# Kernel tuning notes

Hardware: AMD Instinct MI355X
Metric: run time of the kernel (lower is better)

## Reference

```python
"""Hybrid autoregressive decoder trunk (Hymba-style parallel head groups).

Each of DEPTH layers:
  h = RMSNorm(x)
  one combined input projection h @ w_in, columns partitioned among three head groups:
    A) Mamba-2 SSD (grouped B/C, causal depthwise conv on x/B/C, chunked scan, SiLU gate + gated RMSNorm)
    B) sliding-window (128) grouped-query softmax attention with learned per-head sinks and a
       T5 relative-position bias table shared by all layers, computed in banded 128-query blocks
    C) GLA linear attention with low-rank data-dependent forget gate (chunked), per-head RMSNorm + swish gate
  x = x + concat(A, B, C) @ w_out
  h = RMSNorm(x); x = x + (silu(causal_dwconv3(h @ w_gate)) * (h @ w_up)) @ w_down
Final RMSNorm.
Input x: (BATCH, SEQ, D_MODEL) float32. Output: (BATCH, SEQ, D_MODEL).
"""
import math
import jax
import jax.numpy as jnp
from jax import lax
import numpy as np

D_MODEL = 4096
BATCH = 2
SEQ = 8192
DEPTH = 2

EPS = 1e-6
SSD_W = 2048
SSD_HEAD_DIM = 64
SSD_HEADS = SSD_W // SSD_HEAD_DIM
SSD_GROUPS = 8
SSD_STATE = 128
SSD_CONV = 4
SSD_CHUNK = 128
SSD_CONV_DIM = SSD_W + 2 * SSD_GROUPS * SSD_STATE
SWA_W = 1024
SWA_HEAD_DIM = 64
SWA_HEADS = SWA_W // SWA_HEAD_DIM
SWA_KV_HEADS = 4
WINDOW = 128
REL_BUCKETS = 32
REL_MAX_DIST = 128
GLA_W = 1024
GLA_HEADS = 4
GLA_DV = GLA_W // GLA_HEADS
GLA_DK = GLA_DV // 2
GLA_K_TOT = GLA_HEADS * GLA_DK
GLA_RANK = 16
GLA_TAU = 16.0
GLA_CHUNK = 64
D_MIX = SSD_W + SWA_W + GLA_W
D_FF = 11008
FFN_CONV = 3
SPLIT_SIZES = (SSD_W, SSD_CONV_DIM, SSD_HEADS,
               SWA_W, SWA_KV_HEADS * SWA_HEAD_DIM, SWA_KV_HEADS * SWA_HEAD_DIM,
               GLA_K_TOT, GLA_K_TOT, GLA_W, GLA_W, GLA_RANK)
D_IN = sum(SPLIT_SIZES)


def rmsnorm(x, w):
    xf = x.astype(jnp.float32)
    y = xf * lax.rsqrt(jnp.mean(xf * xf, axis=-1, keepdims=True) + EPS)
    return (y * w.astype(jnp.float32)).astype(x.dtype)


def causal_dwconv(x, w, b):
    K = w.shape[0]
    S = x.shape[1]
    xp = jnp.pad(x, ((0, 0), (K - 1, 0), (0, 0)))
    y = b
    for i in range(K):
        y = y + xp[:, i:i + S] * w[i]
    return y


def t5_bucket(dist):
    max_exact = REL_BUCKETS // 2
    d = jnp.maximum(dist.astype(jnp.float32), 1.0)
    large = max_exact + (jnp.log(d / max_exact) / math.log(REL_MAX_DIST / max_exact)
                         * (REL_BUCKETS - max_exact)).astype(jnp.int32)
    large = jnp.minimum(large, REL_BUCKETS - 1)
    return jnp.where(dist < max_exact, dist, large)


def t5_window_bias(rel_bias):
    qi = jnp.arange(WINDOW)[:, None]
    kj = jnp.arange(2 * WINDOW)[None, :]
    dist = jnp.clip(qi + WINDOW - kj, 0, WINDOW - 1)
    b = rel_bias[t5_bucket(dist)]
    b = jnp.transpose(b, (2, 0, 1))
    return b.reshape(SWA_KV_HEADS, SWA_HEADS // SWA_KV_HEADS, WINDOW, 2 * WINDOW).astype(jnp.float32)


def ssd_chunked(x, dt, A, Bm, Cm):
    b, s, h, p = x.shape
    g, n = Bm.shape[2], Bm.shape[3]
    r = h // g
    L = SSD_CHUNK
    c = s // L
    xd = (x * dt[..., None]).reshape(b, c, L, g, r, p)
    a_cs = jnp.cumsum((dt * A).reshape(b, c, L, g, r), axis=2)
    Bc = Bm.reshape(b, c, L, g, n)
    Cc = Cm.reshape(b, c, L, g, n)
    tril = jnp.tril(jnp.ones((L, L), bool))
    seg = a_cs[:, :, :, None] - a_cs[:, :, None, :]
    decay = jnp.exp(jnp.where(tril[:, :, None, None], seg, -jnp.inf))
    cb = jnp.einsum('bclgn,bcsgn->bclsg', Cc, Bc)
    y_diag = jnp.einsum('bclsgr,bcsgrp->bclgrp', cb[..., None] * decay, xd)
    decay_to_end = jnp.exp(a_cs[:, :, -1:] - a_cs)
    states = jnp.einsum('bcsgn,bcsgrp->bcgrpn', Bc, xd * decay_to_end[..., None])
    chunk_decay = jnp.exp(a_cs[:, :, -1])

    def step(hs, inp):
        st, dec = inp
        return hs * dec[..., None, None] + st, hs

    h0 = jnp.zeros((b, g, r, p, n), jnp.float32)
    _, prev = lax.scan(step, h0, (jnp.moveaxis(states, 1, 0), jnp.moveaxis(chunk_decay, 1, 0)))
    prev = jnp.moveaxis(prev, 0, 1)
    y_off = jnp.einsum('bclgn,bcgrpn->bclgrp', Cc, prev) * jnp.exp(a_cs)[..., None]
    return (y_diag + y_off).reshape(b, s, h, p)


def ssd_mixer(z, xbc, dt_raw, conv_w, conv_b, dt_bias, a_log, d_skip, norm_w):
    Bsz, S, _ = z.shape
    f32 = jnp.float32
    xbc = jax.nn.silu(causal_dwconv(xbc, conv_w, conv_b))
    xs, Bm, Cm = jnp.split(xbc, [SSD_W, SSD_W + SSD_GROUPS * SSD_STATE], axis=-1)
    xs = xs.astype(f32).reshape(Bsz, S, SSD_HEADS, SSD_HEAD_DIM)
    Bm = Bm.astype(f32).reshape(Bsz, S, SSD_GROUPS, SSD_STATE)
    Cm = Cm.astype(f32).reshape(Bsz, S, SSD_GROUPS, SSD_STATE)
    dt = jax.nn.softplus(dt_raw.astype(f32) + dt_bias.astype(f32))
    A = -jnp.exp(a_log.astype(f32))
    y = ssd_chunked(xs, dt, A, Bm, Cm) + xs * d_skip.astype(f32)[:, None]
    y = y.reshape(Bsz, S, SSD_W) * jax.nn.silu(z.astype(f32))
    yg = y.reshape(Bsz, S, SSD_GROUPS, SSD_W // SSD_GROUPS)
    yg = yg * lax.rsqrt(jnp.mean(yg * yg, axis=-1, keepdims=True) + EPS)
    return (yg.reshape(Bsz, S, SSD_W) * norm_w.astype(f32)).astype(z.dtype)


def swa_mixer(q, k, v, sinks, bias, norm_w):
    Bsz, S, _ = q.shape
    W = WINDOW
    nb = S // W
    G = SWA_HEADS // SWA_KV_HEADS
    f32 = jnp.float32
    qb = q.reshape(Bsz, nb, W, SWA_KV_HEADS, G, SWA_HEAD_DIM)
    k = k.reshape(Bsz, S, SWA_KV_HEADS, SWA_HEAD_DIM)
    v = v.reshape(Bsz, S, SWA_KV_HEADS, SWA_HEAD_DIM)

    def band(t):
        prev = jnp.pad(t, ((0, 0), (W, 0), (0, 0), (0, 0)))[:, :S]
        shp = (Bsz, nb, W, SWA_KV_HEADS, SWA_HEAD_DIM)
        return jnp.concatenate([prev.reshape(shp), t.reshape(shp)], axis=2)

    kb, vb = band(k), band(v)
    s = jnp.einsum('bnqhgd,bnkhd->bnhgqk', qb, kb).astype(f32) * (SWA_HEAD_DIM ** -0.5) + bias
    qi = jnp.arange(W)[:, None]
    kj = jnp.arange(2 * W)[None, :]
    dist = qi + W - kj
    valid = (dist >= 0) & (dist < W)
    valid_blk = jnp.where((jnp.arange(nb) == 0)[:, None, None], valid & (kj >= W), valid)
    s = jnp.where(valid_blk[None, :, None, None], s, -jnp.inf)
    sk = sinks.astype(f32).reshape(SWA_KV_HEADS, G)[None, None, :, :, None, None]
    m = jnp.maximum(jnp.max(s, axis=-1, keepdims=True), sk)
    p = jnp.exp(s - m)
    p = p / (jnp.sum(p, axis=-1, keepdims=True) + jnp.exp(sk - m))
    o = jnp.einsum('bnhgqk,bnkhd->bnqhgd', p.astype(v.dtype), vb).reshape(Bsz, S, SWA_W)
    return rmsnorm(o, norm_w)


def gla_mixer(q, k, v, g_out, g_lr, w_gate, b_gate, norm_w):
    Bsz, S, _ = q.shape
    L = GLA_CHUNK
    c = S // L
    f32 = jnp.float32
    log_a = jax.nn.log_sigmoid(g_lr.astype(f32) @ w_gate.astype(f32) + b_gate.astype(f32)) / GLA_TAU
    shp_k = (Bsz, c, L, GLA_HEADS, GLA_DK)
    q = q.astype(f32).reshape(shp_k) * (GLA_DK ** -0.5)
    k = k.astype(f32).reshape(shp_k)
    v = v.astype(f32).reshape(Bsz, c, L, GLA_HEADS, GLA_DV)
    b_cum = jnp.cumsum(log_a.reshape(shp_k), axis=2)
    q_dec = q * jnp.exp(b_cum)
    k_inv = k * jnp.exp(-b_cum)
    causal = jnp.tril(jnp.ones((L, L), bool))
    att = jnp.where(causal, jnp.einsum('bclhk,bcshk->bchls', q_dec, k_inv), 0.0)
    o = jnp.einsum('bchls,bcshv->bclhv', att, v)
    k_end = k * jnp.exp(b_cum[:, :, -1:] - b_cum)
    states = jnp.einsum('bcshk,bcshv->bchkv', k_end, v)
    decay = jnp.exp(b_cum[:, :, -1])

    def step(st_c, inp):
        st, dec = inp
        return st_c * dec[..., None] + st, st_c

    s0 = jnp.zeros((Bsz, GLA_HEADS, GLA_DK, GLA_DV), f32)
    _, prev = lax.scan(step, s0, (jnp.moveaxis(states, 1, 0), jnp.moveaxis(decay, 1, 0)))
    prev = jnp.moveaxis(prev, 0, 1)
    o = o + jnp.einsum('bclhk,bchkv->bclhv', q_dec, prev)
    o = o.reshape(Bsz, S, GLA_HEADS, GLA_DV)
    o = o * lax.rsqrt(jnp.mean(o * o, axis=-1, keepdims=True) + EPS) * norm_w.astype(f32)
    o = o.reshape(Bsz, S, GLA_W) * jax.nn.silu(g_out.astype(f32))
    return o.astype(g_out.dtype)


def setup_inputs(seed: int = 0) -> dict:
    key = jax.random.key(seed)
    ks = jax.random.split(key, 24)
    f32 = jnp.float32
    Ld = DEPTH

    def nrm(k, shape, scale):
        return jax.random.normal(k, shape, f32) * scale

    def gain(k, shape):
        return 1.0 + 0.02 * jax.random.normal(k, shape, f32)

    dt0 = jnp.exp(jax.random.uniform(ks[5], (Ld, SSD_HEADS), f32, math.log(1e-3), math.log(1e-1)))
    dt_bias = dt0 + jnp.log(-jnp.expm1(-dt0))
    a_log = jnp.log(jax.random.uniform(ks[6], (Ld, SSD_HEADS), f32, 1.0, 16.0))
    return {
        "x": nrm(ks[0], (BATCH, SEQ, D_MODEL), 1.0),
        "attn_norm": gain(ks[1], (Ld, D_MODEL)),
        "w_in": nrm(ks[2], (Ld, D_MODEL, D_IN), D_MODEL ** -0.5),
        "ssd_conv_w": nrm(ks[3], (Ld, SSD_CONV, SSD_CONV_DIM), SSD_CONV ** -0.5),
        "ssd_conv_b": nrm(ks[4], (Ld, SSD_CONV_DIM), 0.02),
        "ssd_dt_bias": dt_bias,
        "ssd_a_log": a_log,
        "ssd_d": 1.0 + 0.1 * jax.random.normal(ks[7], (Ld, SSD_HEADS), f32),
        "ssd_norm": gain(ks[8], (Ld, SSD_W)),
        "swa_sinks": nrm(ks[9], (Ld, SWA_HEADS), 1.0),
        "swa_norm": gain(ks[10], (Ld, SWA_W)),
        "gla_w_gate": nrm(ks[11], (Ld, GLA_RANK, GLA_K_TOT), GLA_RANK ** -0.5),
        "gla_b_gate": nrm(ks[12], (Ld, GLA_K_TOT), 0.5),
        "gla_norm": gain(ks[13], (Ld, GLA_DV)),
        "w_out": nrm(ks[14], (Ld, D_MIX, D_MODEL), D_MIX ** -0.5),
        "ffn_norm": gain(ks[15], (Ld, D_MODEL)),
        "w_gate": nrm(ks[16], (Ld, D_MODEL, D_FF), D_MODEL ** -0.5),
        "w_up": nrm(ks[17], (Ld, D_MODEL, D_FF), D_MODEL ** -0.5),
        "ffn_conv_w": nrm(ks[18], (Ld, FFN_CONV, D_FF), FFN_CONV ** -0.5),
        "ffn_conv_b": nrm(ks[19], (Ld, D_FF), 0.02),
        "w_down": nrm(ks[20], (Ld, D_FF, D_MODEL), D_FF ** -0.5),
        "rel_bias": nrm(ks[21], (REL_BUCKETS, SWA_HEADS), 0.5),
        "final_norm": gain(ks[22], (D_MODEL,)),
    }


def reference(x, attn_norm, w_in, ssd_conv_w, ssd_conv_b, ssd_dt_bias, ssd_a_log, ssd_d, ssd_norm,
              swa_sinks, swa_norm, gla_w_gate, gla_b_gate, gla_norm, w_out, ffn_norm, w_gate, w_up,
              ffn_conv_w, ffn_conv_b, w_down, rel_bias, final_norm):
    bias = t5_window_bias(rel_bias)
    split_at = [int(i) for i in np.cumsum(SPLIT_SIZES)[:-1]]
    for l in range(DEPTH):
        h = rmsnorm(x, attn_norm[l])
        proj = h @ w_in[l]
        (z, xbc, dt_raw, sq, sk, sv, gq, gk, gv, gg, glr) = jnp.split(proj, split_at, axis=-1)
        y_a = ssd_mixer(z, xbc, dt_raw, ssd_conv_w[l], ssd_conv_b[l], ssd_dt_bias[l],
                        ssd_a_log[l], ssd_d[l], ssd_norm[l])
        y_b = swa_mixer(sq, sk, sv, swa_sinks[l], bias, swa_norm[l])
        y_c = gla_mixer(gq, gk, gv, gg, glr, gla_w_gate[l], gla_b_gate[l], gla_norm[l])
        x = x + jnp.concatenate([y_a, y_b, y_c], axis=-1) @ w_out[l]
        h = rmsnorm(x, ffn_norm[l])
        gate = causal_dwconv(h @ w_gate[l], ffn_conv_w[l], ffn_conv_b[l])
        x = x + (jax.nn.silu(gate) * (h @ w_up[l])) @ w_down[l]
    return rmsnorm(x, final_norm)
```

## Files before the change

### kernel.hip

```cpp
#include <hip/hip_runtime.h>
#include <cstdio>
#include <cstdint>
namespace pg8 {
#define PG8_LAS __attribute__((address_space(3)))
typedef unsigned short bf16_t;
typedef short bf16x8 __attribute__((ext_vector_type(8)));
typedef float f32x4 __attribute__((ext_vector_type(4)));
typedef unsigned u32x4 __attribute__((ext_vector_type(4)));
constexpr int BM = 256, BK = 64, HALF = 128, HTB = HALF * BK * 2  , STAGE_BYTES = 8 * HTB, NXCD = 8, WGM = 8;

__host__ __device__ __forceinline__ int lds_byte(int r, int c) { const int st = (r >> 4) * 2 + (c >> 5), rr = r & 15, cc = c & 31, ob = rr * 64 + cc * 2; return st * 1024 + (ob ^ (((ob >> 9) & 1) << 5)); }
__host__ __device__ __forceinline__ void stage_rc(int b, int& R, int& C) { const int st = b / 1024, sb = b % 1024, swz = sb ^ (((sb >> 9) & 1) << 5); R = (st >> 1) * 16 + swz / 64; C = (st & 1) * 32 + (swz % 64) / 2; }
__host__ __device__ __forceinline__ int perm32(int rho) { const int n = rho >> 4, i = rho & 15; return 8 * (i >> 2) + 4 * n + (i & 3); }

struct Unit { int pm, pn; };
struct Gemm { const bf16_t* A; const bf16_t* Bt; int M, N, K; };

struct StaticOrder {
    int nM, nN, nwg, G, c;
    __host__ __device__ void init(int M, int N, int G_, int c_) { nM = M / BM; nN = N / BM; nwg = nM * nN; G = G_; c = c_; }
    __host__ __device__ bool next(int i, Unit& u) const {
        const long L = (long)i * G + c; if (L >= nwg) return false;
        int wgid = (int)L; { const int q = nwg / NXCD, r = nwg % NXCD, xcd = wgid % NXCD, off = wgid / NXCD; wgid = (xcd < r ? xcd * (q + 1) : r * (q + 1) + (xcd - r) * q) + off; }
        const int nig = WGM * nN, gid = wgid / nig, fm = gid * WGM, gsz = (nM - fm) < WGM ? (nM - fm) : WGM;
        u.pm = fm + ((wgid % nig) % gsz); u.pn = (wgid % nig) / gsz; return true;
    }
    __device__ __forceinline__ void a_ready(const Unit&) const {}
    __device__ __forceinline__ void done(const Unit&) const {}
};

__device__ __forceinline__ unsigned cvt_pk_bf16(float lo, float hi) { unsigned r; asm volatile("v_cvt_pk_bf16_f32 %0, %1, %2" : "=v"(r) : "v"(lo), "v"(hi)); return r; }

struct EpiBf16 {
    static constexpr bool PERM = true, AFTER_DRAIN = false;
    bf16_t* O; int ldc;
    __device__ __forceinline__ void operator()(const f32x4 (&acc)[2][2][4][2], const Unit& u, int wr, int wc, int fr, int fq) const {
        const int row0 = u.pm * BM + wr * 64 + fr; const int col0 = u.pn * BM + wc * 32 + 8 * fq;
#pragma unroll
        for (int ai = 0; ai < 2; ++ai)
#pragma unroll
            for (int m = 0; m < 4; ++m) { bf16_t* rowp = O + (size_t)(row0 + ai * HALF + m * 16) * ldc + col0;
#pragma unroll
                for (int bj = 0; bj < 2; ++bj) { const f32x4 v0 = acc[ai][bj][m][0], v1 = acc[ai][bj][m][1];
                    u32x4 w; w.x = cvt_pk_bf16(v0[0], v0[1]); w.y = cvt_pk_bf16(v0[2], v0[3]); w.z = cvt_pk_bf16(v1[0], v1[1]); w.w = cvt_pk_bf16(v1[2], v1[3]);
                    *(u32x4*)(rowp + bj * HALF) = w; } }
    }
};
template <int CTRL> __device__ __forceinline__ float dpp_old(float old, float v) { return __int_as_float(__builtin_amdgcn_update_dpp(__float_as_int(old), __float_as_int(v), CTRL, 0xf, 0xf, false)); }
struct EpiGateUp {
    static constexpr bool PERM = true, AFTER_DRAIN = false;
    bf16_t* ACT; const float* cw; const float* cb; float* HTG; float* HTU; float* HBG; int dff;
    __device__ __forceinline__ void operator()(const f32x4 (&acc)[2][2][4][2], const Unit& u, int wr, int wc, int fr, int fq) const {
        const int j0 = u.pn * 128 + wc * 32 + 8 * fq;
        float w0[8], w1[8], w2[8], bb[8];
#pragma unroll
        for (int h = 0; h < 2; ++h) { const f32x4 a = *(const f32x4*)(cw + j0 + 4 * h), b = *(const f32x4*)(cw + dff + j0 + 4 * h), c = *(const f32x4*)(cw + 2 * dff + j0 + 4 * h), d = *(const f32x4*)(cb + j0 + 4 * h);
#pragma unroll
            for (int e = 0; e < 4; ++e) { w0[4 * h + e] = a[e]; w1[4 * h + e] = b[e]; w2[4 * h + e] = c[e]; bb[4 * h + e] = d[e]; } }
#pragma unroll
        for (int ai = 0; ai < 2; ++ai) {
            const int rowb = u.pm * BM + ai * HALF + wr * 64; const size_t blk = (size_t)(rowb >> 6);
#pragma unroll
            for (int m = 0; m < 4; ++m) {
                const int row = rowb + 16 * m + fr; float o[8];
#pragma unroll
                for (int n = 0; n < 2; ++n)
#pragma unroll
                    for (int e = 0; e < 4; ++e) { const int k = 4 * n + e; const float g0 = acc[ai][0][m][n][e], up = acc[ai][1][m][n][e]; const float gp = m > 0 ? acc[ai][0][m > 0 ? m - 1 : 0][n][e] : 0.f;
                        const float g1 = dpp_old<0x111>(dpp_old<0x121>(0.f, gp), g0), g2 = dpp_old<0x112>(dpp_old<0x122>(0.f, gp), g0);
                        const float gc = bb[k] + w0[k] * g2 + w1[k] * g1 + w2[k] * g0; o[k] = gc / (1.f + __expf(-gc)) * up; }
                u32x4 w; w.x = cvt_pk_bf16(o[0], o[1]); w.y = cvt_pk_bf16(o[2], o[3]); w.z = cvt_pk_bf16(o[4], o[5]); w.w = cvt_pk_bf16(o[6], o[7]);
                *(u32x4*)(ACT + (size_t)row * dff + j0) = w;
                if (m == 0 && fr < 2) { float* pg = HTG + (blk * 2 + fr) * dff + j0; float* pu = HTU + (blk * 2 + fr) * dff + j0;
                    *(f32x4*)pg = acc[ai][0][0][0]; *(f32x4*)(pg + 4) = acc[ai][0][0][1]; *(f32x4*)pu = acc[ai][1][0][0]; *(f32x4*)(pu + 4) = acc[ai][1][0][1]; }
                if (m == 3 && fr >= 14) { float* pg = HBG + (blk * 2 + (fr - 14)) * dff + j0; *(f32x4*)pg = acc[ai][0][3][0]; *(f32x4*)(pg + 4) = acc[ai][0][3][1]; }
            }
        }
    }
};
struct EpiRes {
    static constexpr bool PERM = false, AFTER_DRAIN = false;
    const float* base; float* out; int ldc;
    __device__ __forceinline__ void operator()(const f32x4 (&acc)[2][2][4][2], const Unit& u, int wr, int wc, int fr, int fq) const {
        const int row0 = u.pm * BM + wr * 64 + fr, col0 = u.pn * BM + wc * 32 + 4 * fq;
#pragma unroll
        for (int ai = 0; ai < 2; ++ai)
#pragma unroll
            for (int m = 0; m < 4; ++m) { const size_t off = (size_t)(row0 + ai * HALF + m * 16) * ldc + col0;
#pragma unroll
                for (int bj = 0; bj < 2; ++bj)
#pragma unroll
                    for (int n = 0; n < 2; ++n) { const f32x4 bs = *(const f32x4*)(base + off + bj * HALF + n * 16); *(f32x4*)(out + off + bj * HALF + n * 16) = bs + acc[ai][bj][m][n]; } }
    }
};
template <class Epi, class Sched, bool ALIGN_EPI = false, bool SP2 = false>
__device__ __forceinline__ void gemm_phase(PG8_LAS unsigned char* lds, const Gemm g, const Sched& S, const Epi& E) {
    const int tid = threadIdx.x, wid = __builtin_amdgcn_readfirstlane(tid >> 6), lane = tid & 63, wr = wid >> 2, wc = wid & 3, fr = lane & 15, fq = lane >> 4;
    const int K = g.K, nt = K / BK;
    unsigned voffA[2], voffB[2];
#pragma unroll
    for (int i = 0; i < 2; ++i) { int R, C; stage_rc(tid * 16 + i * 8192, R, C); const int Rb = Epi::PERM ? ((R & ~31) + perm32(R & 31)) : R;
        voffA[i] = (unsigned)(R * K + C) * 2u; voffB[i] = (unsigned)(Rb * K + C) * 2u; }
    const size_t kstep = (size_t)(BK * 2);
    const size_t hstep = (size_t)HALF * K * 2;
    const size_t tstep = 2 * hstep;
    const unsigned ldsw = (unsigned)wid * 1024u;
    const int aoff = lds_byte(wr * 64 + fr, fq * 8), boff = lds_byte(wc * 32 + fr, fq * 8);
#define PG8_SA(b, h) (((b) * 2 + (h)) * HTB)
#define PG8_SB(b, h) ((4 + (b) * 2 + (h)) * HTB)
#define PG8_STAGE(bufoff, gbase, voff) do { _Pragma("unroll") for (int _i = 0; _i < 2; ++_i) \
        __builtin_amdgcn_global_load_lds((const unsigned*)((const char*)(gbase) + (voff)[_i]), (PG8_LAS unsigned*)(lds + (bufoff) + ldsw + _i * 8192), 16, 0, 0); } while (0)
#define PG8_LDA(dst, b, h) do { _Pragma("unroll") for (int m = 0; m < 4; ++m) _Pragma("unroll") for (int k = 0; k < 2; ++k) dst[m][k] = *(const PG8_LAS bf16x8*)(lds + PG8_SA(b, h) + aoff + m * 2048 + k * 1024); } while (0)
#define PG8_LDB(dst, b, h) do { _Pragma("unroll") for (int n = 0; n < 2; ++n) _Pragma("unroll") for (int k = 0; k < 2; ++k) dst[n][k] = *(const PG8_LAS bf16x8*)(lds + PG8_SB(b, h) + boff + n * 2048 + k * 1024); } while (0)
#define PG8_MMA(ai, bj, At, Bt) do { __builtin_amdgcn_s_setprio(1); _Pragma("unroll") for (int m = 0; m < 4; ++m) _Pragma("unroll") for (int n = 0; n < 2; ++n) _Pragma("unroll") for (int k = 0; k < 2; ++k) \
        acc[ai][bj][m][n] = __builtin_amdgcn_mfma_f32_16x16x32_bf16(Bt[n][k], At[m][k], acc[ai][bj][m][n], 0, 0, 0); __builtin_amdgcn_s_setprio(0); } while (0)
#define PG8_WAIT_V(n) asm volatile("s_waitcnt vmcnt(" #n ")" ::: "memory")
#define PG8_WAIT_L(n) asm volatile("s_waitcnt lgkmcnt(" #n ")" ::: "memory")
#define PG8_BAR __builtin_amdgcn_s_barrier()
#define PG8_SCHED __builtin_amdgcn_sched_barrier(0)
    Unit cur, nxt; int ui = 0;
    if (!S.next(0, cur)) return;
    f32x4 acc[2][2][4][2];
#pragma unroll
    for (int a = 0; a < 2; ++a)
#pragma unroll
        for (int b = 0; b < 2; ++b)
#pragma unroll
            for (int m = 0; m < 4; ++m)
#pragma unroll
                for (int n = 0; n < 2; ++n) acc[a][b][m][n] = (f32x4){0.f, 0.f, 0.f, 0.f};
    bf16x8 At[4][2], B0[2][2], B1[2][2];
    const char* cA = (const char*)g.A + (size_t)cur.pm * tstep; const char* cB = (const char*)g.Bt + (size_t)cur.pn * tstep;
    S.a_ready(cur);
    if constexpr (SP2) {
        PG8_STAGE(PG8_SB(0, 0), cB, voffB); PG8_STAGE(PG8_SB(0, 1), cB + hstep, voffB); PG8_STAGE(PG8_SA(0, 0), cA, voffA); PG8_STAGE(PG8_SA(0, 1), cA + hstep, voffA);
        if (wr == 1) PG8_BAR;
        PG8_WAIT_V(2); PG8_BAR;
        PG8_STAGE(PG8_SB(1, 0), cB + kstep, voffB); PG8_STAGE(PG8_SA(1, 0), cA + kstep, voffA); PG8_STAGE(PG8_SB(1, 1), cB + hstep + kstep, voffB);
        PG8_WAIT_V(6); PG8_BAR;
    } else {
        PG8_STAGE(PG8_SB(0, 0), cB, voffB); PG8_STAGE(PG8_SA(0, 0), cA, voffA); PG8_STAGE(PG8_SB(0, 1), cB + hstep, voffB); PG8_STAGE(PG8_SA(0, 1), cA + hstep, voffA);
        if (wr == 1) PG8_BAR;
        PG8_WAIT_V(4); PG8_BAR;
        PG8_STAGE(PG8_SB(1, 0), cB + kstep, voffB); PG8_STAGE(PG8_SA(1, 0), cA + kstep, voffA); PG8_STAGE(PG8_SB(1, 1), cB + hstep + kstep, voffB);
        PG8_WAIT_V(6); PG8_BAR;
    }
    for (;;) {
        const bool has_next = S.next(ui + 1, nxt);
        const char* nA = has_next ? (const char*)g.A + (size_t)nxt.pm * tstep : cA; const char* nB = has_next ? (const char*)g.Bt + (size_t)nxt.pn * tstep : cB;
        for (int t = 0; t < nt; t += 2) {
            const bool last = (t == nt - 2);
            const char* a1 = cA + (size_t)(t + 1) * kstep;
            const char* a2 = last ? nA : cA + (size_t)(t + 2) * kstep; const char* b2 = last ? nB : cB + (size_t)(t + 2) * kstep;
            const char* a3 = a2 + kstep; const char* b3 = b2 + kstep;
            if (last && has_next) S.a_ready(nxt);
            if constexpr (SP2) {
            PG8_LDB(B0, 0, 0); PG8_LDB(B1, 0, 1); PG8_SCHED; PG8_LDA(At, 0, 0); PG8_STAGE(PG8_SA(1, 1), a1 + hstep, voffA);
            PG8_WAIT_V(8); PG8_WAIT_L(0); PG8_BAR; PG8_MMA(0, 0, At, B0); PG8_MMA(0, 1, At, B1); PG8_BAR; PG8_SCHED;
            PG8_LDA(At, 0, 1); PG8_STAGE(PG8_SB(0, 0), b2, voffB); PG8_STAGE(PG8_SB(0, 1), b2 + hstep, voffB); PG8_STAGE(PG8_SA(0, 0), a2, voffA);
            PG8_WAIT_V(8); PG8_WAIT_L(0); PG8_BAR; PG8_MMA(1, 0, At, B0); PG8_MMA(1, 1, At, B1); PG8_BAR; PG8_SCHED;
            PG8_LDB(B0, 1, 0); PG8_LDB(B1, 1, 1); PG8_SCHED; PG8_LDA(At, 1, 0); PG8_STAGE(PG8_SA(0, 1), a2 + hstep, voffA);
            PG8_WAIT_V(8); PG8_WAIT_L(0); PG8_BAR; PG8_MMA(0, 0, At, B0); PG8_MMA(0, 1, At, B1); PG8_BAR; PG8_SCHED;
            PG8_LDA(At, 1, 1); PG8_STAGE(PG8_SB(1, 0), b3, voffB); PG8_STAGE(PG8_SB(1, 1), b3 + hstep, voffB); PG8_STAGE(PG8_SA(1, 0), a3, voffA);
            PG8_WAIT_V(8); PG8_WAIT_L(0); PG8_BAR; PG8_MMA(1, 0, At, B0); PG8_MMA(1, 1, At, B1); PG8_BAR; PG8_SCHED;
            } else {
            PG8_LDB(B0, 0, 0); PG8_SCHED; PG8_LDA(At, 0, 0); PG8_STAGE(PG8_SA(1, 1), a1 + hstep, voffA);
            PG8_WAIT_L(8); PG8_BAR; PG8_WAIT_L(0); PG8_MMA(0, 0, At, B0); PG8_BAR; PG8_SCHED;
            PG8_LDB(B1, 0, 1); PG8_STAGE(PG8_SB(0, 0), b2, voffB);
            PG8_BAR; PG8_WAIT_L(0); PG8_MMA(0, 1, At, B1); PG8_BAR;
            PG8_LDA(At, 0, 1); PG8_STAGE(PG8_SA(0, 0), a2, voffA);
            PG8_BAR; PG8_WAIT_L(0); PG8_MMA(1, 0, At, B0); PG8_BAR; PG8_SCHED;
            PG8_STAGE(PG8_SB(0, 1), b2 + hstep, voffB);
            PG8_WAIT_V(6); PG8_BAR; PG8_MMA(1, 1, At, B1); PG8_BAR;
            PG8_LDB(B0, 1, 0); PG8_SCHED; PG8_LDA(At, 1, 0); PG8_STAGE(PG8_SA(0, 1), a2 + hstep, voffA);
            PG8_WAIT_L(8); PG8_BAR; PG8_WAIT_L(0); PG8_MMA(0, 0, At, B0); PG8_BAR; PG8_SCHED;
            PG8_LDB(B1, 1, 1); PG8_STAGE(PG8_SB(1, 0), b3, voffB);
            PG8_BAR; PG8_WAIT_L(0); PG8_MMA(0, 1, At, B1); PG8_BAR;
            PG8_LDA(At, 1, 1); PG8_STAGE(PG8_SA(1, 0), a3, voffA);
            PG8_BAR; PG8_WAIT_L(0); PG8_MMA(1, 0, At, B0); PG8_BAR; PG8_SCHED;
            PG8_STAGE(PG8_SB(1, 1), b3 + hstep, voffB);
            PG8_WAIT_V(6); PG8_BAR; PG8_MMA(1, 1, At, B1); PG8_BAR;
            }
        }
        if constexpr (ALIGN_EPI) { if (wr == 0) PG8_BAR; }
        if constexpr (!Epi::AFTER_DRAIN) { E(acc, cur, wr, wc, fr, fq); S.done(cur); }
        if (!has_next) break;
#pragma unroll
        for (int a = 0; a < 2; ++a)
#pragma unroll
            for (int b = 0; b < 2; ++b)
#pragma unroll
                for (int m = 0; m < 4; ++m)
#pragma unroll
                    for (int n = 0; n < 2; ++n) acc[a][b][m][n] = (f32x4){0.f, 0.f, 0.f, 0.f};
        cur = nxt; cA = nA; cB = nB; ++ui;
        if constexpr (ALIGN_EPI) { if (wr == 1) PG8_BAR; }
    }
    PG8_WAIT_V(0);
    if constexpr (!ALIGN_EPI) { if (wr == 0) PG8_BAR; }
    PG8_BAR;
    if constexpr (Epi::AFTER_DRAIN) { E.fused(acc, cur, wr, wc, fr, fq, lds, wid, lane); S.done(cur); }
#undef PG8_SA
#undef PG8_SB
#undef PG8_STAGE
#undef PG8_LDA
#undef PG8_LDB
#undef PG8_MMA
#undef PG8_WAIT_V
#undef PG8_WAIT_L
#undef PG8_BAR
#undef PG8_SCHED
}
}

constexpr int NWAVES = 8, NTHR = NWAVES * 64;
constexpr int BATCH = 2, SEQ = 8192, M = BATCH * SEQ, DM = 4096, DEPTH = 2;
constexpr int SSD_W = 2048, SSD_H = 32, SSD_CD = 4096;
constexpr int SWA_W = 1024, SWA_H = 16;
constexpr int GLA_W = 1024, GLA_KT = 512;
constexpr int DFF = 11008, DIN = 10800, DINP = 11008, DGU = 2 * DFF;
constexpr float EPS = 1e-6f;
constexpr int C_Z = 0, C_XBC = 2048, C_DT = 6144, C_SQ = 6176, C_SK = 7200, C_SV = 7456, C_GQ = 7712, C_GK = 8224, C_GV = 8736, C_GG = 9760, C_GLR = 10784;
enum { I_X = 0, I_ATTN_NORM, I_W_IN, I_SSD_CONV_W, I_SSD_CONV_B, I_SSD_DT_BIAS, I_SSD_A_LOG, I_SSD_D, I_SSD_NORM, I_SWA_SINKS, I_SWA_NORM, I_GLA_W_GATE, I_GLA_B_GATE, I_GLA_NORM,
       I_W_OUT, I_FFN_NORM, I_W_GATE, I_W_UP, I_FFN_CONV_W, I_FFN_CONV_B, I_W_DOWN, I_REL_BIAS, I_FINAL_NORM, N_IN };

constexpr size_t MiB = 1u << 20;
constexpr size_t WS_CTL = 0, CTL_ZERO_BYTES = 1 * MiB;
constexpr size_t WS_WIN = 1 * MiB;
constexpr size_t WS_WOUT = 87 * MiB;
constexpr size_t WS_WGU = 119 * MiB;
constexpr size_t WS_WDN = 291 * MiB;
constexpr size_t WS_H = 377 * MiB;
constexpr size_t WS_R = 505 * MiB;
constexpr size_t WS_PROJ = WS_R;
constexpr size_t WS_XBC = WS_R + 344 * MiB;
constexpr size_t WS_QD = WS_R + 472 * MiB;
constexpr size_t WS_KI = WS_R + 488 * MiB;
constexpr size_t WS_DT = WS_R + 520 * MiB;
constexpr size_t WS_ACS = WS_R + 522 * MiB;
constexpr size_t WS_DEC = WS_R + 524 * MiB;
constexpr size_t WS_GDEC = WS_R + 525 * MiB;
constexpr size_t WS_ST = WS_R + 528 * MiB;
constexpr size_t WS_PV = WS_R + 656 * MiB;
constexpr size_t WS_GST = WS_R + 720 * MiB;
constexpr size_t WS_GPV = WS_R + 848 * MiB;
constexpr size_t WS_OSWA = WS_R + 912 * MiB;
constexpr size_t WS_Y = WS_R + 976 * MiB;
constexpr size_t WS_ACT = WS_R + 688 * MiB;
constexpr size_t WS_HTG = WS_R + 1032 * MiB, WS_HTU = WS_R + 1054 * MiB, WS_HBG = WS_R + 1076 * MiB;
constexpr size_t WS_END = WS_R + 1104 * MiB;
static_assert(DEPTH == 2 && (size_t)DINP * DM * 2 == 86 * MiB && (size_t)DGU * DM * 2 == 172 * MiB && (size_t)M * DINP * 2 == 344 * MiB , "ws map");
constexpr int CW_BAR = 4096;

constexpr int RING_BYTES = 131072;
constexpr int MISC_OFF = RING_BYTES + 320;
constexpr int LDS_BYTES = 147456;

#define GAS __attribute__((address_space(1)))
#define LAS __attribute__((address_space(3)))
typedef unsigned short bf16;
typedef unsigned v4u __attribute__((ext_vector_type(4)));
typedef unsigned v2u __attribute__((ext_vector_type(2)));
typedef float f32x4 __attribute__((ext_vector_type(4)));
typedef GAS unsigned gu32;
#define RLX_AGENT __ATOMIC_RELAXED, __HIP_MEMORY_SCOPE_AGENT
#define LDS_WAIT() asm volatile("s_waitcnt lgkmcnt(0)" ::: "memory")
__device__ __forceinline__ unsigned f2bf(float f) { unsigned u = __builtin_bit_cast(unsigned, f); return (u + 0x7fffu + ((u >> 16) & 1u)) >> 16; }
__device__ __forceinline__ unsigned pk2(float lo, float hi) { return f2bf(lo) | (f2bf(hi) << 16); }
__device__ __forceinline__ float bflo(unsigned w) { return __uint_as_float(w << 16); }
__device__ __forceinline__ float bfhi(unsigned w) { return __uint_as_float(w & 0xffff0000u); }
__device__ __forceinline__ float bf1(bf16 h) { return __uint_as_float((unsigned)h << 16); }
__device__ __forceinline__ float silu_f(float x) { return x / (1.f + __expf(-x)); }
__device__ __forceinline__ float wave_sum(float v) {
#pragma unroll
    for (int o = 1; o < 64; o <<= 1) v += __shfl_xor(v, o);
    return v;
}
template <int CTRL> __device__ __forceinline__ float dpp_f(float v) { return __int_as_float(__builtin_amdgcn_update_dpp(0, __float_as_int(v), CTRL, 0xf, 0xf, false)); }
__device__ __forceinline__ float row16_sum(float v) { v += dpp_f<0xB1>(v); v += dpp_f<0x4E>(v); v += dpp_f<0x124>(v); v += dpp_f<0x128>(v); return v; }
__device__ __forceinline__ float pair_sum(float v) { return v + dpp_f<0xB1>(v); }
#define XB_TMO      128
#define XB_XCNT(j)  (256  + 64 * (j))
#define XB_XSUB(j)  (1280 + 64 * (j))
#define XB_XGEN(j)  (2304 + 64 * (j))
#define XB_TOP      3328
#define XB_TOPGEN   3392
#define XCD_BAR_WORDS 3456
#define XB_SPIN_CAP (1u << 18)

__device__ __forceinline__ unsigned xb_ld(unsigned* p)              { return __hip_atomic_load(p, __ATOMIC_RELAXED, __HIP_MEMORY_SCOPE_AGENT); }
__device__ __forceinline__ unsigned xb_add(unsigned* p, unsigned v) { return __hip_atomic_fetch_add(p, v, __ATOMIC_RELAXED, __HIP_MEMORY_SCOPE_AGENT); }
__device__ __forceinline__ unsigned xb_xcc_id() { return (unsigned)__builtin_amdgcn_s_getreg((3 << 11) | 20) & 0xFu; }
#define XB_SPIN(cond, bar) do { unsigned _sp = 0; while (cond) { __builtin_amdgcn_s_sleep(1); \
    if ((++_sp & 255u) == 0u) { if (xb_ld(&(bar)[XB_TMO])) break; if (_sp > XB_SPIN_CAP) { atomicAdd(&(bar)[XB_TMO], 1u); break; } } } } while (0)

struct XcdBarrier {
    unsigned* bar; unsigned x;
    volatile LAS unsigned* st;
};

__device__ __forceinline__ XcdBarrier xcd_barrier_post(unsigned* bar, volatile LAS unsigned* st) {
    XcdBarrier b; b.bar = bar; b.x = xb_xcc_id(); b.st = st;
    if (threadIdx.x == 0) (void)xb_add(&bar[XB_XCNT(b.x)], 1u);
    return b;
}
__device__ __forceinline__ void xcd_barrier_complete(unsigned* bar, unsigned x, unsigned& nloc, unsigned& nx) {
    const unsigned G = gridDim.x * gridDim.y * gridDim.z;
    unsigned sum, cnt, mine, sp = 0u;
    for (;;) {
        sum = 0u; cnt = 0u; mine = 0u;
#pragma unroll
        for (unsigned j = 0; j < 16; ++j) { const unsigned c = xb_ld(&bar[XB_XCNT(j)]); sum += c; cnt += (c > 0u) ? 1u : 0u; mine = (j == x) ? c : mine; }
        if (sum == G) break;
        __builtin_amdgcn_s_sleep(1);
        if ((++sp & 255u) == 0u) { if (xb_ld(&bar[XB_TMO])) break; if (sp > XB_SPIN_CAP) { atomicAdd(&bar[XB_TMO], 1u); break; } }
    }
    nloc = mine > 0u ? mine : 1u; nx = cnt > 0u ? cnt : 1u;
}

__device__ __forceinline__ void xcd_barrier(const XcdBarrier& b) {
    asm volatile("s_waitcnt vmcnt(0)" ::: "memory");
    __syncthreads();
    if (threadIdx.x == 0) {
        unsigned* bar = b.bar;
        __builtin_amdgcn_s_waitcnt(0);
        unsigned nloc = b.st[0], nx = b.st[1];
        if (nloc == 0u) { xcd_barrier_complete(bar, b.x, nloc, nx); b.st[0] = nloc; b.st[1] = nx; }
        const unsigned old = xb_add(&bar[XB_XSUB(b.x)], 1u);
        const unsigned gen = old / nloc;
        if (old + 1u == (gen + 1u) * nloc) {
            __builtin_amdgcn_fence(__ATOMIC_RELEASE, "agent");
            asm volatile("s_waitcnt vmcnt(0)" ::: "memory");
            const unsigned og = xb_add(&bar[XB_TOP], 1u);
            const unsigned tg = og / nx;
            if (og + 1u == (tg + 1u) * nx) xb_add(&bar[XB_TOPGEN], 1u);
            else XB_SPIN(xb_ld(&bar[XB_TOPGEN]) == tg, bar);
            __builtin_amdgcn_fence(__ATOMIC_ACQUIRE, "agent");
            xb_add(&bar[XB_XGEN(b.x)], 1u);
            asm volatile("s_waitcnt vmcnt(0)" ::: "memory");
        } else {
            XB_SPIN(xb_ld(&bar[XB_XGEN(b.x)]) == gen, bar);
            __builtin_amdgcn_fence(__ATOMIC_ACQUIRE, "agent");
            asm volatile("s_waitcnt vmcnt(0)" ::: "memory");
        }
    }
    __syncthreads();
}

struct Args { const float* in[N_IN]; float* out; unsigned char* ws; int ph_lo, ph_hi, li, pad; };
struct Ctx {
    LAS unsigned char* lds;
    int tid, lane, wave, G, bid;
    const float* const* in; float* out; unsigned char* ws;
};
__device__ const unsigned char T5_BUCKET[128] = {0, 1, 2, 3, 4, 5, 6, 7, 8, 9, 10, 11, 12, 13, 14, 15, 16, 16, 16, 17, 17, 18, 18, 18, 19, 19, 19, 20, 20, 20, 20, 21, 21, 21, 21, 22, 22, 22, 22, 22, 23, 23, 23, 23, 23, 23, 24, 24, 24, 24, 24, 24, 25, 25, 25, 25, 25, 25, 25, 26, 26, 26, 26, 26, 26, 26, 26, 27, 27, 27, 27, 27, 27, 27, 27, 27, 27, 28, 28, 28, 28, 28, 28, 28, 28, 28, 28, 29, 29, 29, 29, 29, 29, 29, 29, 29, 29, 29, 29, 30, 30, 30, 30, 30, 30, 30, 30, 30, 30, 30, 30, 30, 30, 31, 31, 31, 31, 31, 31, 31, 31, 31, 31, 31, 31, 31, 31, 31};

struct TItem { const float* src; bf16* dst; int N, K, nvalid; };
__device__ __forceinline__ TItem titem_decode(Ctx& C, int l, int it) {
    constexpr int I_IN = 64 * 344, I_OUT = 64 * 128, I_G = 64 * 344;
    TItem t; int r = it, kb, nb;
    if (r < I_IN) { kb = r / 344; nb = r % 344; t.N = DIN; t.K = DM; t.src = C.in[I_W_IN] + (size_t)l * DM * DIN; t.dst = (bf16*)(C.ws + WS_WIN) + (size_t)(32 * nb) * DM; }
    else if ((r -= I_IN) < I_OUT) { kb = r / 128; nb = r % 128; t.N = DM; t.K = DM; t.src = C.in[I_W_OUT] + (size_t)l * DM * DM; t.dst = (bf16*)(C.ws + WS_WOUT) + (size_t)(32 * nb) * DM; }
    else if ((r -= I_OUT) < I_G) { kb = r / 344; nb = r % 344; t.N = DFF; t.K = DM; t.src = C.in[I_W_GATE] + (size_t)l * DM * DFF; t.dst = (bf16*)(C.ws + WS_WGU) + (size_t)(256 * (nb >> 2) + 32 * (nb & 3)) * DM; }
    else if ((r -= I_G) < I_G) { kb = r / 344; nb = r % 344; t.N = DFF; t.K = DM; t.src = C.in[I_W_UP] + (size_t)l * DM * DFF; t.dst = (bf16*)(C.ws + WS_WGU) + (size_t)(256 * (nb >> 2) + 128 + 32 * (nb & 3)) * DM; }
    else { r -= I_G; kb = r / 128; nb = r % 128; t.N = DM; t.K = DFF; t.src = C.in[I_W_DOWN] + (size_t)l * DFF * DM; t.dst = (bf16*)(C.ws + WS_WDN) + (size_t)(32 * nb) * DFF; }
    t.src += (size_t)(64 * kb) * t.N + 32 * nb; t.dst += 64 * kb;
    const int rem = t.N - 32 * nb; t.nvalid = rem >= 32 ? 32 : (rem > 0 ? rem : 0);
    return t;
}
__device__ __forceinline__ void titem_load(const TItem& t, float (&v)[32], int lane) {
    const bool nv = (lane & 31) < t.nvalid; const float* p = t.src + (size_t)(lane >> 5) * t.N + (lane & 31);
#pragma unroll
    for (int i = 0; i < 32; ++i) v[i] = nv ? p[(size_t)(2 * i) * t.N] : 0.f;
}
__device__ __forceinline__ void titem_store(const TItem& t, const float (&v)[32], LAS float* scr, int lane) {
#pragma unroll
    for (int i = 0; i < 32; ++i) scr[(2 * i + (lane >> 5)) * 33 + (lane & 31)] = v[i];
    LDS_WAIT(); asm volatile("" ::: "memory");
    const int c = lane & 7;
#pragma unroll
    for (int j = 0; j < 4; ++j) { const int n = (lane >> 3) + 8 * j; const LAS float* s = scr + (8 * c) * 33 + n;
        v4u o; o.x = pk2(s[0 * 33], s[1 * 33]); o.y = pk2(s[2 * 33], s[3 * 33]); o.z = pk2(s[4 * 33], s[5 * 33]); o.w = pk2(s[6 * 33], s[7 * 33]);
        *(GAS v4u*)(t.dst + (size_t)n * t.K + 8 * c) = o; }
    LDS_WAIT(); asm volatile("" ::: "memory");
}
__device__ __forceinline__ void convert_weights(Ctx& C, int l) {
    LAS float* scr = (LAS float*)(C.lds + C.wave * 16384);
    const int gw = C.bid * NWAVES + C.wave, NGW = C.G * NWAVES;
    constexpr int NITEMS = 64 * 344 * 3 + 64 * 128 + 172 * 128;
    int it = gw; if (it >= NITEMS) return;
    TItem cur = titem_decode(C, l, it); float va[32], vb[32];
    titem_load(cur, va, C.lane);
    for (;;) {
        int nx = it + NGW; TItem tn = cur; const bool hn = nx < NITEMS;
        if (hn) { tn = titem_decode(C, l, nx); titem_load(tn, vb, C.lane); }
        titem_store(cur, va, scr, C.lane);
        if (!hn) break;
        nx += NGW; const bool hn2 = nx < NITEMS; TItem t2 = tn;
        if (hn2) { t2 = titem_decode(C, l, nx); titem_load(t2, va, C.lane); }
        titem_store(tn, vb, scr, C.lane);
        if (!hn2) break;
        cur = t2; it = nx;
    }
}
__device__ __forceinline__ void rmsnorm_row_bf16(const float* xrow, const float* w, bf16* orow, int lane) {
    const GAS f32x4* xr = (const GAS f32x4*)xrow + lane; const GAS f32x4* wr = (const GAS f32x4*)w + lane;
    f32x4 v[16]; float ss = 0.f;
#pragma unroll
    for (int j = 0; j < 16; ++j) { v[j] = xr[64 * j]; ss += (v[j].x * v[j].x + v[j].y * v[j].y) + (v[j].z * v[j].z + v[j].w * v[j].w); }
    const float rstd = 1.f / sqrtf(wave_sum(ss) * (1.f / DM) + EPS);
    GAS v2u* o8 = (GAS v2u*)orow + lane;
#pragma unroll
    for (int j = 0; j < 16; ++j) { const f32x4 g = wr[64 * j]; v2u o; o.x = pk2(v[j].x * rstd * g.x, v[j].y * rstd * g.y); o.y = pk2(v[j].z * rstd * g.z, v[j].w * rstd * g.w); o8[64 * j] = o; }
}
__device__ __forceinline__ void rmsnorm_phase(Ctx& C, const float* X, const float* w, bf16* H) {
    const int gw = C.bid * NWAVES + C.wave, NGW = C.G * NWAVES;
    for (int m = gw; m < M; m += NGW) rmsnorm_row_bf16(X + (size_t)m * DM, w, H + (size_t)m * DM, C.lane);
}
__device__ __forceinline__ void final_norm_phase(Ctx& C, float* X, const float* w) {
    const int gw = C.bid * NWAVES + C.wave, NGW = C.G * NWAVES;
    for (int m = gw; m < M; m += NGW) {
        GAS f32x4* xr = (GAS f32x4*)(X + (size_t)m * DM) + C.lane; const GAS f32x4* wr = (const GAS f32x4*)w + C.lane;
        f32x4 v[16]; float ss = 0.f;
#pragma unroll
        for (int j = 0; j < 16; ++j) { v[j] = xr[64 * j]; ss += (v[j].x * v[j].x + v[j].y * v[j].y) + (v[j].z * v[j].z + v[j].w * v[j].w); }
        const float rstd = 1.f / sqrtf(wave_sum(ss) * (1.f / DM) + EPS);
#pragma unroll
        for (int j = 0; j < 16; ++j) { const f32x4 g = wr[64 * j]; xr[64 * j] = v[j] * rstd * g; }
    }
}

typedef short bf16x8 __attribute__((ext_vector_type(8)));
typedef short s16x4 __attribute__((ext_vector_type(4)));
__device__ __forceinline__ f32x4 mfma16(bf16x8 a, bf16x8 b, f32x4 c) { return __builtin_amdgcn_mfma_f32_16x16x32_bf16(a, b, c, 0, 0, 0); }
__device__ __forceinline__ bf16x8 pack8(f32x4 lo, f32x4 hi) { v4u w; w.x = pg8::cvt_pk_bf16(lo.x, lo.y); w.y = pg8::cvt_pk_bf16(lo.z, lo.w); w.z = pg8::cvt_pk_bf16(hi.x, hi.y); w.w = pg8::cvt_pk_bf16(hi.z, hi.w); return __builtin_bit_cast(bf16x8, w); }
__device__ __forceinline__ bf16x8 gfrag(const bf16* Mx, size_t ld, int row0, int k0, int lane) { return *(const GAS bf16x8*)(Mx + (size_t)(row0 + (lane & 15)) * ld + k0 + 8 * (lane >> 4)); }
__device__ __forceinline__ bf16x8 trfrag(const LAS unsigned char* img, int stride, int r0, int r1, int col0, int lane) {
    const int q = (lane & 15) >> 2, p = lane & 3;
    const s16x4 a = __builtin_amdgcn_ds_read_tr16_b64_v4i16((LAS s16x4*)(img + (r0 + q) * stride + (col0 + 4 * p) * 2));
    const s16x4 b = __builtin_amdgcn_ds_read_tr16_b64_v4i16((LAS s16x4*)(img + (r1 + q) * stride + (col0 + 4 * p) * 2));
    return __builtin_shufflevector(a, b, 0, 1, 2, 3, 4, 5, 6, 7);
}
__device__ __forceinline__ float xsum4(float v) { v += __shfl_xor(v, 16); v += __shfl_xor(v, 32); return v; }
__device__ __forceinline__ float xmax4(float v) { v = fmaxf(v, __shfl_xor(v, 16)); v = fmaxf(v, __shfl_xor(v, 32)); return v; }

constexpr int SWA_VSTRIDE = 144;
constexpr int SWA_V_BYTES = 192 * SWA_VSTRIDE;
__device__ __forceinline__ void swa_unit_mfma(Ctx& C, int l, int unit) {
    const int b = unit >> 7, qb = unit & 127, q0 = qb * 64;
    const int tid = C.tid, lane = C.lane, w = C.wave, c = lane & 15, hq = lane >> 4;
    LAS unsigned char* Vimg = C.lds;
    LAS float* tb = (LAS float*)(C.lds + 30720);
    LAS float* ssqx = (LAS float*)(C.lds + 30720 + 12288);
    const bf16* PROJ = (const bf16*)(C.ws + WS_PROJ); float* OSWA = (float*)(C.ws + WS_OSWA); bf16* Y = (bf16*)(C.ws + WS_Y);
    const bf16* Pb = PROJ + (size_t)b * SEQ * DINP;
    __syncthreads();
    for (int i = tid; i < 16 * 192; i += NTHR) { const int hd = i / 192, x = i % 192, dist = x - 32; tb[i] = (dist >= 0 && dist < 128) ? C.in[I_REL_BIAS][T5_BUCKET[dist] * SWA_H + hd] : 0.f; }
    if (tid < 16 * 9) *(LAS v4u*)(Vimg + (192 + tid / 9) * SWA_VSTRIDE + 16 * (tid % 9)) = (v4u){0u, 0u, 0u, 0u};
    const int g = w >> 1, qhalf = w & 1;
    float ssq0 = 0.f, ssq1 = 0.f;
    for (int kvh = 0; kvh < 4; ++kvh) {
        const int head = kvh * 4 + g;
        __syncthreads();
#pragma unroll
        for (int it = 0; it < 3; ++it) { const int idx = tid + NTHR * it, j = idx >> 3, cg = idx & 7; int s = q0 - 128 + j; s = s < 0 ? 0 : s;
            const v4u v = *(const GAS v4u*)(Pb + (size_t)s * DINP + C_SV + kvh * 64 + 8 * cg); *(LAS v4u*)(Vimg + j * SWA_VSTRIDE + 16 * cg) = v; }
        __syncthreads();
        const float sink = C.in[I_SWA_SINKS][l * SWA_H + head];
#pragma nounroll
        for (int qt = 0; qt < 2; ++qt) {
            const int j0 = 32 * qhalf + 16 * qt;
            const bf16x8 qf0 = gfrag(Pb + C_SQ + head * 64, DINP, q0 + j0, 0, lane), qf1 = gfrag(Pb + C_SQ + head * 64, DINP, q0 + j0, 32, lane);
            f32x4 sacc[10];
#pragma unroll
            for (int kt = 0; kt < 10; ++kt) {
                int srow = q0 - 128 + j0 + 16 * kt + c; srow = srow < 0 ? 0 : srow; srow = srow > q0 + 63 ? q0 + 63 : srow;
                const bf16* kp = Pb + (size_t)srow * DINP + C_SK + kvh * 64 + 8 * hq;
                const bf16x8 k0 = *(const GAS bf16x8*)kp, k1 = *(const GAS bf16x8*)(kp + 32);
                f32x4 a = (f32x4){0.f, 0.f, 0.f, 0.f}; a = mfma16(k0, qf0, a); a = mfma16(k1, qf1, a); sacc[kt] = a;
            }
            float mx = sink;
#pragma unroll
            for (int kt = 0; kt < 10; ++kt)
#pragma unroll
                for (int r = 0; r < 4; ++r) { const int dist = c + 128 - 16 * kt - 4 * hq - r; const int s = q0 - 128 + j0 + 16 * kt + 4 * hq + r;
                    const bool valid = (dist >= 0) && (dist < 128) && (s >= 0);
                    const float sc = valid ? sacc[kt][r] * 0.125f + tb[head * 192 + dist + 32] : -1e30f;
                    sacc[kt][r] = sc; mx = fmaxf(mx, sc); }
            mx = xmax4(mx); float sum = 0.f;
#pragma unroll
            for (int kt = 0; kt < 10; ++kt)
#pragma unroll
                for (int r = 0; r < 4; ++r) { const float p = __expf(sacc[kt][r] - mx); sacc[kt][r] = p; sum += p; }
            sum = xsum4(sum); const float inv = 1.f / (sum + __expf(sink - mx));
            f32x4 oacc[4];
#pragma unroll
            for (int dt = 0; dt < 4; ++dt) oacc[dt] = (f32x4){0.f, 0.f, 0.f, 0.f};
#pragma unroll
            for (int ks = 0; ks < 5; ++ks) { const bf16x8 pf = pack8(sacc[2 * ks], sacc[2 * ks + 1]);
#pragma unroll
                for (int dt = 0; dt < 4; ++dt) oacc[dt] = mfma16(trfrag(Vimg, SWA_VSTRIDE, j0 + 32 * ks + 4 * hq, j0 + 32 * ks + 16 + 4 * hq, 16 * dt, lane), pf, oacc[dt]); }
            float sq = 0.f; float* op = OSWA + (size_t)(b * SEQ + q0 + j0 + c) * SWA_W + head * 64 + 4 * hq;
#pragma unroll
            for (int dt = 0; dt < 4; ++dt) { const f32x4 o = oacc[dt] * inv; sq += (o.x * o.x + o.y * o.y) + (o.z * o.z + o.w * o.w); *(GAS f32x4*)(op + 16 * dt) = o; }
            if (qt == 0) ssq0 += sq; else ssq1 += sq;
        }
    }
    ssq0 = xsum4(ssq0); ssq1 = xsum4(ssq1);
    if (hq == 0) { ssqx[w * 32 + c] = ssq0; ssqx[w * 32 + 16 + c] = ssq1; }
    asm volatile("s_waitcnt vmcnt(0)" ::: "memory");
    __syncthreads();
    const float* swa_norm = C.in[I_SWA_NORM] + (size_t)l * SWA_W;
#pragma nounroll
    for (int qt = 0; qt < 2; ++qt) { const int qi = 16 * qt + c;
        const float tot = ssqx[(qhalf + 0) * 32 + qi] + ssqx[(qhalf + 2) * 32 + qi] + ssqx[(qhalf + 4) * 32 + qi] + ssqx[(qhalf + 6) * 32 + qi];
        const float rstd = 1.f / sqrtf(tot * (1.f / 1024.f) + EPS);
        const size_t row = (size_t)(b * SEQ + q0 + 32 * qhalf + qi);
#pragma unroll
        for (int kvh = 0; kvh < 4; ++kvh)
#pragma unroll
            for (int dt = 0; dt < 4; ++dt) { const int col = (kvh * 4 + g) * 64 + 16 * dt + 4 * hq; const f32x4 o = *(const GAS f32x4*)(OSWA + row * SWA_W + col); const f32x4 gn = *(const GAS f32x4*)(swa_norm + col);
                v2u ow; ow.x = pk2(o.x * rstd * gn.x, o.y * rstd * gn.y); ow.y = pk2(o.z * rstd * gn.z, o.w * rstd * gn.w); *(GAS v2u*)(Y + row * DM + 2048 + col) = ow; } }
}

constexpr int N_SWA_UNITS = BATCH * (SEQ / 64);

constexpr int SSD_L = 128, SSD_NC = SEQ / SSD_L, GLA_L = 64, GLA_NC = SEQ / GLA_L;
constexpr int N_SSD_CU = BATCH * SSD_NC * 8, N_GLA_CU = BATCH * GLA_NC * 4;
constexpr int XI_STRIDE = 528, BI_STRIDE = 272;

__device__ __forceinline__ void prep_phase(Ctx& C, int l) {
    const bf16* PROJ = (const bf16*)(C.ws + WS_PROJ); bf16* XBC = (bf16*)(C.ws + WS_XBC);
    const int tid = C.tid, lane = C.lane;
    { const int gw = C.bid * NWAVES + C.wave;
      if ((gw & 15) == 0 && (gw >> 4) < BATCH * SSD_NC && lane < SSD_H) {
          const int bc = gw >> 4; const size_t row0 = (size_t)bc * SSD_L;
          float* DT = (float*)(C.ws + WS_DT); float* ACS = (float*)(C.ws + WS_ACS); float* DEC = (float*)(C.ws + WS_DEC);
          const float dtb = C.in[I_SSD_DT_BIAS][l * SSD_H + lane], Ah = -expf(C.in[I_SSD_A_LOG][l * SSD_H + lane]);
          float cs = 0.f;
#pragma unroll 8
          for (int s = 0; s < SSD_L; ++s) { const float xr = bf1(PROJ[(row0 + s) * DINP + C_DT + lane]) + dtb; const float dt = xr > 20.f ? xr : log1pf(expf(xr)); cs += dt * Ah;
              DT[(row0 + s) * SSD_H + lane] = dt; ACS[(row0 + s) * SSD_H + lane] = cs; }
          DEC[bc * SSD_H + lane] = expf(cs);
      } }
    { const float* conv_w = C.in[I_SSD_CONV_W] + (size_t)l * 4 * SSD_CD; const float* conv_b = C.in[I_SSD_CONV_B] + (size_t)l * SSD_CD;
      constexpr int NIT = (M / 16) * 512;
      for (int it = C.bid * NTHR + tid; it < NIT; it += C.G * NTHR) {
          const int cg = it & 511, rb = it >> 9, c0 = 8 * cg, t0 = 16 * rb;
          float wv[4][8], bb[8];
#pragma unroll
          for (int i = 0; i < 4; ++i) { const f32x4 a = *(const GAS f32x4*)(conv_w + i * SSD_CD + c0), b2 = *(const GAS f32x4*)(conv_w + i * SSD_CD + c0 + 4);
              wv[i][0] = a.x; wv[i][1] = a.y; wv[i][2] = a.z; wv[i][3] = a.w; wv[i][4] = b2.x; wv[i][5] = b2.y; wv[i][6] = b2.z; wv[i][7] = b2.w; }
          { const f32x4 a = *(const GAS f32x4*)(conv_b + c0), b2 = *(const GAS f32x4*)(conv_b + c0 + 4); bb[0] = a.x; bb[1] = a.y; bb[2] = a.z; bb[3] = a.w; bb[4] = b2.x; bb[5] = b2.y; bb[6] = b2.z; bb[7] = b2.w; }
          float x0[8], x1[8], x2[8];
          const bool first = (t0 % SEQ) == 0;
          { v4u r0 = (v4u){0u, 0u, 0u, 0u}, r1 = r0, r2 = r0;
            if (!first) { r0 = *(const GAS v4u*)(PROJ + (size_t)(t0 - 3) * DINP + C_XBC + c0); r1 = *(const GAS v4u*)(PROJ + (size_t)(t0 - 2) * DINP + C_XBC + c0); r2 = *(const GAS v4u*)(PROJ + (size_t)(t0 - 1) * DINP + C_XBC + c0); }
            x0[0] = bflo(r0.x); x0[1] = bfhi(r0.x); x0[2] = bflo(r0.y); x0[3] = bfhi(r0.y); x0[4] = bflo(r0.z); x0[5] = bfhi(r0.z); x0[6] = bflo(r0.w); x0[7] = bfhi(r0.w);
            x1[0] = bflo(r1.x); x1[1] = bfhi(r1.x); x1[2] = bflo(r1.y); x1[3] = bfhi(r1.y); x1[4] = bflo(r1.z); x1[5] = bfhi(r1.z); x1[6] = bflo(r1.w); x1[7] = bfhi(r1.w);
            x2[0] = bflo(r2.x); x2[1] = bfhi(r2.x); x2[2] = bflo(r2.y); x2[3] = bfhi(r2.y); x2[4] = bflo(r2.z); x2[5] = bfhi(r2.z); x2[6] = bflo(r2.w); x2[7] = bfhi(r2.w); }
#pragma unroll 4
          for (int r = 0; r < 16; ++r) {
              const v4u rw = *(const GAS v4u*)(PROJ + (size_t)(t0 + r) * DINP + C_XBC + c0);
              float x3[8], o[8];
              x3[0] = bflo(rw.x); x3[1] = bfhi(rw.x); x3[2] = bflo(rw.y); x3[3] = bfhi(rw.y); x3[4] = bflo(rw.z); x3[5] = bfhi(rw.z); x3[6] = bflo(rw.w); x3[7] = bfhi(rw.w);
#pragma unroll
              for (int e = 0; e < 8; ++e) { const float a = bb[e] + wv[0][e] * x0[e] + wv[1][e] * x1[e] + wv[2][e] * x2[e] + wv[3][e] * x3[e]; o[e] = silu_f(a); x0[e] = x1[e]; x1[e] = x2[e]; x2[e] = x3[e]; }
              v4u ow; ow.x = pk2(o[0], o[1]); ow.y = pk2(o[2], o[3]); ow.z = pk2(o[4], o[5]); ow.w = pk2(o[6], o[7]);
              *(GAS v4u*)(XBC + (size_t)(t0 + r) * SSD_CD + c0) = ow;
          }
      } }
    { LAS float* glr = (LAS float*)C.lds;
      bf16* QD = (bf16*)(C.ws + WS_QD); bf16* KI = (bf16*)(C.ws + WS_KI); float* GDEC = (float*)(C.ws + WS_GDEC);
      const float* w_gate = C.in[I_GLA_W_GATE] + (size_t)l * 16 * GLA_KT; const float bgv = C.in[I_GLA_B_GATE][l * GLA_KT + tid];
      float wg[16];
#pragma unroll
      for (int r = 0; r < 16; ++r) wg[r] = w_gate[r * GLA_KT + tid];
      for (int ck = C.bid; ck < BATCH * GLA_NC; ck += C.G) {
          const size_t row0 = (size_t)ck * GLA_L;
          __syncthreads();
          if (tid < 128) { const int t = tid >> 1, hf = tid & 1; const v4u r = *(const GAS v4u*)(PROJ + (row0 + t) * DINP + C_GLR + 8 * hf);
              *(LAS f32x4*)(glr + t * 16 + 8 * hf) = (f32x4){bflo(r.x), bfhi(r.x), bflo(r.y), bfhi(r.y)}; *(LAS f32x4*)(glr + t * 16 + 8 * hf + 4) = (f32x4){bflo(r.z), bfhi(r.z), bflo(r.w), bfhi(r.w)}; }
          __syncthreads();
          float cum = 0.f;
#pragma unroll 8
          for (int t = 0; t < GLA_L; ++t) {
              const float qv = bf1(PROJ[(row0 + t) * DINP + C_GQ + tid]), kv = bf1(PROJ[(row0 + t) * DINP + C_GK + tid]);
              float z = bgv;
#pragma unroll
              for (int r4 = 0; r4 < 4; ++r4) { const f32x4 gv = *(const LAS f32x4*)(glr + t * 16 + 4 * r4); z += gv.x * wg[4 * r4] + gv.y * wg[4 * r4 + 1] + gv.z * wg[4 * r4 + 2] + gv.w * wg[4 * r4 + 3]; }
              const float ls = fminf(z, 0.f) - log1pf(expf(-fabsf(z))); cum += ls * 0.0625f;
              const float e = expf(cum);
              QD[(row0 + t) * GLA_KT + tid] = (bf16)f2bf(qv * 0.08838834764831845f * e); KI[(row0 + t) * GLA_KT + tid] = (bf16)f2bf(kv / e);
          }
          GDEC[(size_t)ck * GLA_KT + tid] = expf(cum);
      } }
}

__device__ __forceinline__ void gla_c1_unit(Ctx& C, int unit) {
    const int h = unit & 3, ck = unit >> 2; const size_t row0 = (size_t)ck * GLA_L;
    const int tid = C.tid, lane = C.lane, w = C.wave, c = lane & 15, hq = lane >> 4;
    LAS unsigned char* KEimg = C.lds; LAS unsigned char* Vimg = C.lds + 64 * BI_STRIDE;
    const bf16* PROJ = (const bf16*)(C.ws + WS_PROJ); const bf16* KI = (const bf16*)(C.ws + WS_KI); const float* GDEC = (const float*)(C.ws + WS_GDEC); float* GST = (float*)(C.ws + WS_GST);
    __syncthreads();
    { const int cg = tid & 15; const f32x4 d0 = *(const GAS f32x4*)(GDEC + (size_t)ck * GLA_KT + h * 128 + 8 * cg), d1 = *(const GAS f32x4*)(GDEC + (size_t)ck * GLA_KT + h * 128 + 8 * cg + 4);
#pragma unroll
      for (int it = 0; it < 2; ++it) { const int t = (tid + NTHR * it) >> 4; const v4u r = *(const GAS v4u*)(KI + (row0 + t) * GLA_KT + h * 128 + 8 * cg);
          v4u o; o.x = pk2(bflo(r.x) * d0.x, bfhi(r.x) * d0.y); o.y = pk2(bflo(r.y) * d0.z, bfhi(r.y) * d0.w); o.z = pk2(bflo(r.z) * d1.x, bfhi(r.z) * d1.y); o.w = pk2(bflo(r.w) * d1.z, bfhi(r.w) * d1.w);
          *(LAS v4u*)(KEimg + t * BI_STRIDE + 16 * cg) = o; } }
#pragma unroll
    for (int it = 0; it < 4; ++it) { const int idx = tid + NTHR * it, t = idx >> 5, cg = idx & 31; *(LAS v4u*)(Vimg + t * XI_STRIDE + 16 * cg) = *(const GAS v4u*)(PROJ + (row0 + t) * DINP + C_GV + h * 256 + 8 * cg); }
    __syncthreads();
    f32x4 acc[16];
#pragma unroll
    for (int nt = 0; nt < 16; ++nt) acc[nt] = (f32x4){0.f, 0.f, 0.f, 0.f};
#pragma unroll
    for (int ks = 0; ks < 2; ++ks) { const bf16x8 af = trfrag(KEimg, BI_STRIDE, 32 * ks + 8 * hq, 32 * ks + 8 * hq + 4, 16 * w, lane);
#pragma unroll
        for (int nt = 0; nt < 16; ++nt) acc[nt] = mfma16(af, trfrag(Vimg, XI_STRIDE, 32 * ks + 8 * hq, 32 * ks + 8 * hq + 4, 16 * nt, lane), acc[nt]); }
    float* gp = GST + (size_t)unit * 32768 + 16 * w + 4 * hq;
#pragma unroll
    for (int nt = 0; nt < 16; ++nt) *(GAS f32x4*)(gp + (size_t)(16 * nt + c) * 128) = acc[nt];
}

__device__ __forceinline__ void scan_phase(Ctx& C) {
    const float* GST = (const float*)(C.ws + WS_GST); bf16* GPV = (bf16*)(C.ws + WS_GPV); const float* GDEC = (const float*)(C.ws + WS_GDEC);
    const float* ST = (const float*)(C.ws + WS_ST); bf16* PV = (bf16*)(C.ws + WS_PV); const float* DEC = (const float*)(C.ws + WS_DEC);
    constexpr int N_G = BATCH * 4 * 256 * 32, N_S = BATCH * SSD_H * 64 * 32;
    for (int it = C.bid * NTHR + C.tid; it < N_G + N_S; it += C.G * NTHR) {
        if (it < N_S) {
            const int n4 = it & 31, p = (it >> 5) & 63, h = (it >> 11) & 31, b = it >> 16;
            f32x4 run = (f32x4){0.f, 0.f, 0.f, 0.f};
#pragma unroll 8
            for (int c = 0; c < SSD_NC; ++c) { const size_t u = (size_t)(b * SSD_NC + c) * SSD_H + h; const size_t off = u * 8192 + p * 128 + 4 * n4;
                const f32x4 x = *(const GAS f32x4*)(ST + off); const float d = DEC[u];
                v2u o; o.x = pk2(run.x, run.y); o.y = pk2(run.z, run.w); *(GAS v2u*)(PV + off) = o;
                run = run * d + x; }
        } else {
            const int i2 = it - N_S; const int k4 = i2 & 31, v = (i2 >> 5) & 255, h = (i2 >> 13) & 3, b = i2 >> 15;
            f32x4 run = (f32x4){0.f, 0.f, 0.f, 0.f};
#pragma unroll 8
            for (int c = 0; c < GLA_NC; ++c) { const size_t ck = (size_t)(b * GLA_NC + c); const size_t off = (ck * 4 + h) * 32768 + v * 128 + 4 * k4;
                const f32x4 x = *(const GAS f32x4*)(GST + off); const f32x4 d = *(const GAS f32x4*)(GDEC + ck * GLA_KT + h * 128 + 4 * k4);
                v2u o; o.x = pk2(run.x, run.y); o.y = pk2(run.z, run.w); *(GAS v2u*)(GPV + off) = o;
                run = run * d + x; }
        }
    }
}

__device__ __forceinline__ void gla_c3_unit(Ctx& C, int l, int unit) {
    const int h = unit & 3, ck = unit >> 2; const size_t row0 = (size_t)ck * GLA_L;
    const int tid = C.tid, lane = C.lane, w = C.wave, c = lane & 15, hq = lane >> 4;
    LAS unsigned char* Vimg = C.lds; LAS float* xch = (LAS float*)(C.lds + 64 * XI_STRIDE);
    const bf16* PROJ = (const bf16*)(C.ws + WS_PROJ); const bf16* QD = (const bf16*)(C.ws + WS_QD); const bf16* KI = (const bf16*)(C.ws + WS_KI); const bf16* GPV = (const bf16*)(C.ws + WS_GPV); bf16* Y = (bf16*)(C.ws + WS_Y);
    __syncthreads();
#pragma unroll
    for (int it = 0; it < 4; ++it) { const int idx = tid + NTHR * it, t = idx >> 5, cg = idx & 31; *(LAS v4u*)(Vimg + t * XI_STRIDE + 16 * cg) = *(const GAS v4u*)(PROJ + (row0 + t) * DINP + C_GV + h * 256 + 8 * cg); }
    const int lt = w >> 1, vh = w & 1;
    bf16x8 qf[4];
#pragma unroll
    for (int ks = 0; ks < 4; ++ks) qf[ks] = gfrag(QD + row0 * GLA_KT + h * 128, GLA_KT, 16 * lt, 32 * ks, lane);
    f32x4 att[4];
#pragma unroll
    for (int st = 0; st < 4; ++st) { f32x4 a = (f32x4){0.f, 0.f, 0.f, 0.f};
        if (st <= lt) {
#pragma unroll
            for (int ks = 0; ks < 4; ++ks) a = mfma16(gfrag(KI + row0 * GLA_KT + h * 128, GLA_KT, 16 * st, 32 * ks, lane), qf[ks], a);
#pragma unroll
            for (int r = 0; r < 4; ++r) if (16 * st + 4 * hq + r > 16 * lt + c) a[r] = 0.f;
        }
        att[st] = a; }
    __syncthreads();
    f32x4 oacc[8];
#pragma unroll
    for (int vt = 0; vt < 8; ++vt) oacc[vt] = (f32x4){0.f, 0.f, 0.f, 0.f};
    const bf16* gpv = GPV + (size_t)unit * 32768;
#pragma unroll
    for (int ks = 0; ks < 4; ++ks)
#pragma unroll
        for (int vt = 0; vt < 8; ++vt) oacc[vt] = mfma16(gfrag(gpv, 128, 16 * (8 * vh + vt), 32 * ks, lane), qf[ks], oacc[vt]);
#pragma unroll
    for (int ks2 = 0; ks2 < 2; ++ks2) { const bf16x8 pf = pack8(att[2 * ks2], att[2 * ks2 + 1]);
#pragma unroll
        for (int vt = 0; vt < 8; ++vt) oacc[vt] = mfma16(trfrag(Vimg, XI_STRIDE, 32 * ks2 + 4 * hq, 32 * ks2 + 16 + 4 * hq, 16 * (8 * vh + vt), lane), pf, oacc[vt]); }
    float ssq = 0.f;
#pragma unroll
    for (int vt = 0; vt < 8; ++vt) ssq += (oacc[vt].x * oacc[vt].x + oacc[vt].y * oacc[vt].y) + (oacc[vt].z * oacc[vt].z + oacc[vt].w * oacc[vt].w);
    ssq = xsum4(ssq);
    if (hq == 0) xch[w * 16 + c] = ssq;
    __syncthreads();
    const float rstd = 1.f / sqrtf((xch[w * 16 + c] + xch[(w ^ 1) * 16 + c]) * (1.f / 256.f) + EPS);
    const float* gla_norm = C.in[I_GLA_NORM] + (size_t)l * 256;
    const size_t row = row0 + 16 * lt + c;
#pragma unroll
    for (int vt = 0; vt < 8; ++vt) { const int v0 = 16 * (8 * vh + vt) + 4 * hq; const f32x4 gn = *(const GAS f32x4*)(gla_norm + v0); const v2u gg = *(const GAS v2u*)(PROJ + row * DINP + C_GG + h * 256 + v0);
        const f32x4 o = oacc[vt]; v2u ow; ow.x = pk2(o.x * rstd * gn.x * silu_f(bflo(gg.x)), o.y * rstd * gn.y * silu_f(bfhi(gg.x))); ow.y = pk2(o.z * rstd * gn.z * silu_f(bflo(gg.y)), o.w * rstd * gn.w * silu_f(bfhi(gg.y)));
        *(GAS v2u*)(Y + row * DM + 3072 + h * 256 + v0) = ow; }
}

__device__ __forceinline__ void ssd_c1_unit(Ctx& C, int unit) {
    const int g = unit & 7, bc = unit >> 3; const size_t row0 = (size_t)bc * SSD_L;
    const int tid = C.tid, lane = C.lane, w = C.wave, c = lane & 15, hq = lane >> 4;
    LAS float* acs = (LAS float*)C.lds; LAS float* dts = acs + 512;
    LAS unsigned char* XWimg = C.lds + 4096; LAS unsigned char* Bimg = C.lds + 4096 + 128 * XI_STRIDE;
    const bf16* XBC = (const bf16*)(C.ws + WS_XBC); const float* DT = (const float*)(C.ws + WS_DT); const float* ACS = (const float*)(C.ws + WS_ACS); float* ST = (float*)(C.ws + WS_ST);
    __syncthreads();
    { const int t = tid >> 2, hh = tid & 3; acs[tid] = ACS[(row0 + t) * SSD_H + 4 * g + hh]; dts[tid] = DT[(row0 + t) * SSD_H + 4 * g + hh]; }
    __syncthreads();
#pragma unroll
    for (int it = 0; it < 8; ++it) { const int idx = tid + NTHR * it, t = idx >> 5, cg = idx & 31, hh = cg >> 3; const float wgt = __expf(acs[127 * 4 + hh] - acs[t * 4 + hh]) * dts[t * 4 + hh];
        const v4u r = *(const GAS v4u*)(XBC + (row0 + t) * SSD_CD + g * 256 + 8 * cg);
        v4u o; o.x = pk2(bflo(r.x) * wgt, bfhi(r.x) * wgt); o.y = pk2(bflo(r.y) * wgt, bfhi(r.y) * wgt); o.z = pk2(bflo(r.z) * wgt, bfhi(r.z) * wgt); o.w = pk2(bflo(r.w) * wgt, bfhi(r.w) * wgt);
        *(LAS v4u*)(XWimg + t * XI_STRIDE + 16 * cg) = o; }
#pragma unroll
    for (int it = 0; it < 4; ++it) { const int idx = tid + NTHR * it, t = idx >> 4, cg = idx & 15; *(LAS v4u*)(Bimg + t * BI_STRIDE + 16 * cg) = *(const GAS v4u*)(XBC + (row0 + t) * SSD_CD + 2048 + g * 128 + 8 * cg); }
    __syncthreads();
    const int hh = w >> 1, ph = w & 1;
    f32x4 acc[8][2];
#pragma unroll
    for (int mt = 0; mt < 8; ++mt) { acc[mt][0] = (f32x4){0.f, 0.f, 0.f, 0.f}; acc[mt][1] = (f32x4){0.f, 0.f, 0.f, 0.f}; }
#pragma unroll
    for (int ks = 0; ks < 4; ++ks) { const int r0 = 32 * ks + 8 * hq;
        const bf16x8 x0 = trfrag(XWimg, XI_STRIDE, r0, r0 + 4, hh * 64 + 32 * ph, lane), x1 = trfrag(XWimg, XI_STRIDE, r0, r0 + 4, hh * 64 + 32 * ph + 16, lane);
#pragma unroll
        for (int mt = 0; mt < 8; ++mt) { const bf16x8 bf = trfrag(Bimg, BI_STRIDE, r0, r0 + 4, 16 * mt, lane); acc[mt][0] = mfma16(bf, x0, acc[mt][0]); acc[mt][1] = mfma16(bf, x1, acc[mt][1]); } }
    float* sp = ST + ((size_t)bc * SSD_H + 4 * g + hh) * 8192 + 4 * hq;
#pragma unroll
    for (int mt = 0; mt < 8; ++mt)
#pragma unroll
        for (int pt = 0; pt < 2; ++pt) *(GAS f32x4*)(sp + (size_t)(32 * ph + 16 * pt + c) * 128 + 16 * mt) = acc[mt][pt];
}

__device__ __forceinline__ void ssd_c3_unit(Ctx& C, int l, int unit) {
    const int g = unit & 7, bc = unit >> 3; const size_t row0 = (size_t)bc * SSD_L;
    const int tid = C.tid, lane = C.lane, w = C.wave, c = lane & 15, hq = lane >> 4;
    LAS float* acs = (LAS float*)C.lds; LAS float* dts = acs + 512;
    LAS unsigned char* Ximg = C.lds + 4096;
    const bf16* PROJ = (const bf16*)(C.ws + WS_PROJ); const bf16* XBC = (const bf16*)(C.ws + WS_XBC); const float* DT = (const float*)(C.ws + WS_DT); const float* ACS = (const float*)(C.ws + WS_ACS);
    const bf16* PV = (const bf16*)(C.ws + WS_PV); bf16* Y = (bf16*)(C.ws + WS_Y);
    __syncthreads();
    { const int t = tid >> 2, hh = tid & 3; acs[tid] = ACS[(row0 + t) * SSD_H + 4 * g + hh]; dts[tid] = DT[(row0 + t) * SSD_H + 4 * g + hh]; }
#pragma unroll
    for (int it = 0; it < 8; ++it) { const int idx = tid + NTHR * it, t = idx >> 5, cg = idx & 31; *(LAS v4u*)(Ximg + t * XI_STRIDE + 16 * cg) = *(const GAS v4u*)(XBC + (row0 + t) * SSD_CD + g * 256 + 8 * cg); }
    bf16x8 cf[4];
#pragma unroll
    for (int ks = 0; ks < 4; ++ks) cf[ks] = gfrag(XBC + row0 * SSD_CD + 3072 + g * 128, SSD_CD, 16 * w, 32 * ks, lane);
    f32x4 cb[8];
#pragma unroll
    for (int st = 0; st < 8; ++st) { f32x4 a = (f32x4){0.f, 0.f, 0.f, 0.f};
        if (st <= w) {
#pragma unroll
            for (int ks = 0; ks < 4; ++ks) a = mfma16(gfrag(XBC + row0 * SSD_CD + 2048 + g * 128, SSD_CD, 16 * st, 32 * ks, lane), cf[ks], a);
        }
        cb[st] = a; }
    __syncthreads();
    const int tl = 16 * w + c; const size_t row = row0 + tl;
    float* YT = (float*)(C.ws + WS_ST) + row * SSD_W + g * 256;
    float ssq = 0.f;
#pragma nounroll
    for (int hh = 0; hh < 4; ++hh) {
        const float acs_l = acs[tl * 4 + hh], el = __expf(acs_l);
        const bf16* pv = PV + ((size_t)bc * SSD_H + 4 * g + hh) * 8192;
        f32x4 ya[4];
#pragma unroll
        for (int pt = 0; pt < 4; ++pt) ya[pt] = (f32x4){0.f, 0.f, 0.f, 0.f};
#pragma unroll
        for (int ks = 0; ks < 4; ++ks)
#pragma unroll
            for (int pt = 0; pt < 4; ++pt) ya[pt] = mfma16(gfrag(pv, 128, 16 * pt, 32 * ks, lane), cf[ks], ya[pt]);
#pragma unroll
        for (int pt = 0; pt < 4; ++pt) ya[pt] = ya[pt] * el;
#pragma unroll
        for (int ks2 = 0; ks2 < 4; ++ks2) {
            if (2 * ks2 <= w) {
                f32x4 lm[2];
#pragma unroll
                for (int t2 = 0; t2 < 2; ++t2)
#pragma unroll
                    for (int r = 0; r < 4; ++r) { const int s = 32 * ks2 + 16 * t2 + 4 * hq + r; const float d = fminf(acs_l - acs[s * 4 + hh], 0.f);
                        lm[t2][r] = (s <= tl) ? cb[2 * ks2 + t2][r] * __expf(d) * dts[s * 4 + hh] : 0.f; }
                const bf16x8 pf = pack8(lm[0], lm[1]);
#pragma unroll
                for (int pt = 0; pt < 4; ++pt) ya[pt] = mfma16(trfrag(Ximg, XI_STRIDE, 32 * ks2 + 4 * hq, 32 * ks2 + 16 + 4 * hq, hh * 64 + 16 * pt, lane), pf, ya[pt]);
            }
        }
        const float Dh = C.in[I_SSD_D][l * SSD_H + 4 * g + hh];
#pragma unroll
        for (int pt = 0; pt < 4; ++pt) { const int col = hh * 64 + 16 * pt + 4 * hq; const v2u xw = *(const LAS v2u*)(Ximg + tl * XI_STRIDE + col * 2); const v2u zz = *(const GAS v2u*)(PROJ + row * DINP + C_Z + g * 256 + col);
            f32x4 v; v.x = (ya[pt].x + Dh * bflo(xw.x)) * silu_f(bflo(zz.x)); v.y = (ya[pt].y + Dh * bfhi(xw.x)) * silu_f(bfhi(zz.x)); v.z = (ya[pt].z + Dh * bflo(xw.y)) * silu_f(bflo(zz.y)); v.w = (ya[pt].w + Dh * bfhi(xw.y)) * silu_f(bfhi(zz.y));
            *(GAS f32x4*)(YT + col) = v; ssq += (v.x * v.x + v.y * v.y) + (v.z * v.z + v.w * v.w); }
    }
    ssq = xsum4(ssq);
    const float rstd = 1.f / sqrtf(ssq * (1.f / 256.f) + EPS);
    const float* ssd_norm = C.in[I_SSD_NORM] + (size_t)l * SSD_W + g * 256;
    asm volatile("s_waitcnt vmcnt(0)" ::: "memory");
#pragma unroll 4
    for (int i = 0; i < 16; ++i) { const int col = 16 * i + 4 * hq; const f32x4 gn = *(const GAS f32x4*)(ssd_norm + col); const f32x4 v = *(const GAS f32x4*)(YT + col);
        v2u ow; ow.x = pk2(v.x * rstd * gn.x, v.y * rstd * gn.y); ow.y = pk2(v.z * rstd * gn.z, v.w * rstd * gn.w); *(GAS v2u*)(Y + row * DM + g * 256 + col) = ow; }
}

__device__ __forceinline__ void mix_c1_phase(Ctx& C, int l) {
    for (int u = C.bid; u < N_SSD_CU; u += C.G) ssd_c1_unit(C, u);
    for (int u = C.bid; u < N_GLA_CU; u += C.G) gla_c1_unit(C, u);
    for (int u = C.bid; u < N_SWA_UNITS; u += C.G) swa_unit_mfma(C, l, u);
}
__device__ __forceinline__ void mix_c3_phase(Ctx& C, int l) {
    for (int u = C.bid; u < N_SSD_CU; u += C.G) ssd_c3_unit(C, l, u);
    for (int u = C.bid; u < N_GLA_CU; u += C.G) gla_c3_unit(C, l, u);
}

__device__ __forceinline__ void act_fixup_phase(Ctx& C, int l) {
    bf16* ACT = (bf16*)(C.ws + WS_ACT); const float* HTG = (const float*)(C.ws + WS_HTG); const float* HTU = (const float*)(C.ws + WS_HTU); const float* HBG = (const float*)(C.ws + WS_HBG);
    const float* cw = C.in[I_FFN_CONV_W] + (size_t)l * 3 * DFF; const float* cb = C.in[I_FFN_CONV_B] + (size_t)l * DFF;
    constexpr int NC4 = DFF / 4, NIT = (M / 64) * 2 * NC4;
    for (int it = C.bid * NTHR + C.tid; it < NIT; it += C.G * NTHR) {
        const int c4 = it % NC4, ri = it / NC4, i = ri & 1, blk = ri >> 1, c0 = 4 * c4; const bool first = (blk % (SEQ / 64)) == 0;
        const f32x4 z4 = (f32x4){0.f, 0.f, 0.f, 0.f};
        const f32x4 g0 = *(const GAS f32x4*)(HTG + ((size_t)blk * 2 + i) * DFF + c0), up = *(const GAS f32x4*)(HTU + ((size_t)blk * 2 + i) * DFF + c0);
        const f32x4 pb1 = first ? z4 : *(const GAS f32x4*)(HBG + ((size_t)(blk - 1) * 2 + 1) * DFF + c0), pb0 = first ? z4 : *(const GAS f32x4*)(HBG + ((size_t)(blk - 1) * 2 + 0) * DFF + c0);
        const f32x4 g1 = i ? *(const GAS f32x4*)(HTG + ((size_t)blk * 2 + 0) * DFF + c0) : pb1, g2 = i ? pb1 : pb0;
        const f32x4 w0 = *(const GAS f32x4*)(cw + c0), w1 = *(const GAS f32x4*)(cw + DFF + c0), w2 = *(const GAS f32x4*)(cw + 2 * DFF + c0), bb = *(const GAS f32x4*)(cb + c0);
        f32x4 o;
#pragma unroll
        for (int e = 0; e < 4; ++e) { const float gc = bb[e] + w0[e] * g2[e] + w1[e] * g1[e] + w2[e] * g0[e]; o[e] = silu_f(gc) * up[e]; }
        v2u ow; ow.x = pk2(o.x, o.y); ow.y = pk2(o.z, o.w); *(GAS v2u*)(ACT + (size_t)(64 * blk + i) * DFF + c0) = ow;
    }
}

constexpr int PH_PER_LAYER = 11, PH_FINAL = DEPTH * PH_PER_LAYER, N_PHASES = PH_FINAL + 1;
#ifndef MK_ONE_LAUNCH
#define MK_ONE_LAUNCH 1
#endif
__global__ void __launch_bounds__(NTHR, 2) fwd_kernel(Args args) {
    extern __shared__ __attribute__((aligned(16))) unsigned char lds[];
    Ctx C;
    C.lds = (LAS unsigned char*)lds;
    C.tid = threadIdx.x; C.lane = C.tid & 63; C.wave = __builtin_amdgcn_readfirstlane(C.tid >> 6);
    C.G = gridDim.x; C.bid = blockIdx.x;
    C.in = args.in; C.out = args.out; C.ws = args.ws;
    volatile LAS unsigned* MISC = (volatile LAS unsigned*)(C.lds + MISC_OFF);
    for (int u = C.tid; u < (LDS_BYTES - RING_BYTES) / 4; u += NTHR) ((LAS unsigned*)(C.lds + RING_BYTES))[u] = 0u;
    __syncthreads();
    gu32* ctl = (gu32*)(args.ws + WS_CTL);
    XcdBarrier bar = xcd_barrier_post((unsigned*)(ctl + CW_BAR) + args.li * XCD_BAR_WORDS, MISC + 8);
    const int lo = args.ph_lo, hi = args.ph_hi;
#define IN(k) (lo <= (k) && (k) < hi)
#define SEAM(k) do { if (IN(k) && IN((k) + 1)) xcd_barrier(bar); } while (0)
    float* xres = args.out;
    bf16* H = (bf16*)(args.ws + WS_H);
#define LAYER_BODY(l) do { \
        const int pb = l * PH_PER_LAYER; \
        const float* xin = (l == 0) ? args.in[I_X] : (const float*)xres; \
        if (IN(pb + 0)) { convert_weights(C, l); rmsnorm_phase(C, xin, args.in[I_ATTN_NORM] + (size_t)l * DM, H); } \
        SEAM(pb + 0); \
        if (IN(pb + 1)) { \
            pg8::Gemm g{H, (const bf16*)(args.ws + WS_WIN), M, DINP, DM}; pg8::StaticOrder S; S.init(M, DINP, C.G, C.bid); \
            pg8::EpiBf16 E{(bf16*)(args.ws + WS_PROJ), DINP}; \
            pg8::gemm_phase<pg8::EpiBf16, pg8::StaticOrder, true, true>(C.lds, g, S, E); \
        } \
        SEAM(pb + 1); \
        if (IN(pb + 2)) prep_phase(C, l); \
        SEAM(pb + 2); \
        if (IN(pb + 3)) mix_c1_phase(C, l); \
        SEAM(pb + 3); \
        if (IN(pb + 4)) scan_phase(C); \
        SEAM(pb + 4); \
        if (IN(pb + 5)) mix_c3_phase(C, l); \
        SEAM(pb + 5); \
        if (IN(pb + 6)) { \
            pg8::Gemm g{(const bf16*)(args.ws + WS_Y), (const bf16*)(args.ws + WS_WOUT), M, DM, DM}; pg8::StaticOrder S; S.init(M, DM, C.G, C.bid); \
            pg8::EpiRes E{xin, xres, DM}; \
            pg8::gemm_phase<pg8::EpiRes, pg8::StaticOrder, true, true>(C.lds, g, S, E); \
        } \
        SEAM(pb + 6); \
        if (IN(pb + 7)) rmsnorm_phase(C, xres, args.in[I_FFN_NORM] + (size_t)l * DM, H); \
        SEAM(pb + 7); \
        if (IN(pb + 8)) { \
            pg8::Gemm g{H, (const bf16*)(args.ws + WS_WGU), M, DGU, DM}; pg8::StaticOrder S; S.init(M, DGU, C.G, C.bid); \
            pg8::EpiGateUp E{(bf16*)(args.ws + WS_ACT), args.in[I_FFN_CONV_W] + (size_t)l * 3 * DFF, args.in[I_FFN_CONV_B] + (size_t)l * DFF, (float*)(args.ws + WS_HTG), (float*)(args.ws + WS_HTU), (float*)(args.ws + WS_HBG), DFF}; \
            pg8::gemm_phase<pg8::EpiGateUp, pg8::StaticOrder, true, true>(C.lds, g, S, E); \
        } \
        SEAM(pb + 8); \
        if (IN(pb + 9)) act_fixup_phase(C, l); \
        SEAM(pb + 9); \
        if (IN(pb + 10)) { \
            pg8::Gemm g{(const bf16*)(args.ws + WS_ACT), (const bf16*)(args.ws + WS_WDN), M, DM, DFF}; pg8::StaticOrder S; S.init(M, DM, C.G, C.bid); \
            pg8::EpiRes E{xres, xres, DM}; \
            pg8::gemm_phase<pg8::EpiRes, pg8::StaticOrder, true, true>(C.lds, g, S, E); \
        } \
        SEAM(pb + 10); \
     \
    } while (0)
    LAYER_BODY(0);
    LAYER_BODY(1);
#undef LAYER_BODY
    if (IN(PH_FINAL)) final_norm_phase(C, xres, args.in[I_FINAL_NORM]);
#undef IN
#undef SEAM
}

extern "C" void kernel_launch(void* const* d_in, const int* in_sizes, int n_in, void* d_out, int out_size, void* d_ws, size_t ws_size, hipStream_t stream) {
    static int grid = 0;
    if (grid == 0) {
        if (n_in != N_IN || out_size != M * DM || ws_size < WS_END) { fprintf(stderr, "kernel_launch: unexpected shapes (n_in %d, out %d, ws %zu < %zu)\n", n_in, out_size, ws_size, (size_t)WS_END); grid = -1; return; }
        int dev = 0, cus = 0, per_cu = 0;
        if (hipGetDevice(&dev) != hipSuccess || hipDeviceGetAttribute(&cus, hipDeviceAttributeMultiprocessorCount, dev) != hipSuccess) { grid = -1; return; }
        if (hipFuncSetAttribute((const void*)fwd_kernel, hipFuncAttributeMaxDynamicSharedMemorySize, LDS_BYTES) != hipSuccess) { fprintf(stderr, "kernel_launch: hipFuncSetAttribute failed\n"); grid = -1; return; }
        if (hipOccupancyMaxActiveBlocksPerMultiprocessor(&per_cu, (const void*)fwd_kernel, NTHR, LDS_BYTES) != hipSuccess || per_cu < 1) { fprintf(stderr, "kernel_launch: occupancy query says %d\n", per_cu); (void)hipGetLastError(); grid = -1; return; }
        grid = cus;
    }
    if (grid < 0) return;
    if (hipMemsetAsync((char*)d_ws + WS_CTL, 0, CTL_ZERO_BYTES, stream) != hipSuccess) return;
    Args a{};
    for (int i = 0; i < N_IN; ++i) a.in[i] = (const float*)d_in[i];
    a.out = (float*)d_out; a.ws = (unsigned char*)d_ws; a.pad = 0;
#if MK_ONE_LAUNCH
    a.ph_lo = 0; a.ph_hi = N_PHASES; a.li = 0;
    hipLaunchKernelGGL(fwd_kernel, dim3(grid), dim3(NTHR), LDS_BYTES, stream, a);
#else
    for (int p = 0; p < N_PHASES; ++p) { a.ph_lo = p; a.ph_hi = p + 1; a.li = p;
        hipLaunchKernelGGL(fwd_kernel, dim3(grid), dim3(NTHR), LDS_BYTES, stream, a); }
#endif
}
```

Measured before the change: 12.64 ms.

## Restructure weight conversion tiles, store scan states in bf16, stage PV/GPV in LDS

Weight fp32→bf16 conversion now works on 128x128 tiles per workgroup with vectorized f32x4 loads and a shared LDS transpose, replacing the per-wave 64x32 items. SSD and GLA chunk states (ST, GST) are written and read as bf16 instead of fp32, halving scan-phase traffic at some precision cost. The c3 units preload PV/GPV state tiles into LDS along with the gate and z values, instead of gathering MFMA fragments from global memory. GLA decay uses fast __expf/__logf intrinsics. MISC_OFF is moved to the end of LDS so the freed space can hold these tiles.

```diff
diff --git a/kernel.hip b/kernel.hip
--- a/kernel.hip
+++ b/kernel.hip
@@ -253,7 +253,7 @@
 constexpr int CW_BAR = 4096;
 
 constexpr int RING_BYTES = 131072;
-constexpr int MISC_OFF = RING_BYTES + 320;
+constexpr int MISC_OFF = 147456 - 256;
 constexpr int LDS_BYTES = 147456;
 
 #define GAS __attribute__((address_space(1)))
@@ -356,52 +356,55 @@
 __device__ const unsigned char T5_BUCKET[128] = {0, 1, 2, 3, 4, 5, 6, 7, 8, 9, 10, 11, 12, 13, 14, 15, 16, 16, 16, 17, 17, 18, 18, 18, 19, 19, 19, 20, 20, 20, 20, 21, 21, 21, 21, 22, 22, 22, 22, 22, 23, 23, 23, 23, 23, 23, 24, 24, 24, 24, 24, 24, 25, 25, 25, 25, 25, 25, 25, 26, 26, 26, 26, 26, 26, 26, 26, 27, 27, 27, 27, 27, 27, 27, 27, 27, 27, 28, 28, 28, 28, 28, 28, 28, 28, 28, 28, 29, 29, 29, 29, 29, 29, 29, 29, 29, 29, 29, 29, 30, 30, 30, 30, 30, 30, 30, 30, 30, 30, 30, 30, 30, 30, 31, 31, 31, 31, 31, 31, 31, 31, 31, 31, 31, 31, 31, 31, 31};
 
 struct TItem { const float* src; bf16* dst; int N, K, nvalid; };
+constexpr int CV_NITEMS = 32 * 86 * 3 + 32 * 32 + 86 * 32;
 __device__ __forceinline__ TItem titem_decode(Ctx& C, int l, int it) {
-    constexpr int I_IN = 64 * 344, I_OUT = 64 * 128, I_G = 64 * 344;
+    constexpr int I_IN = 32 * 86, I_OUT = 32 * 32, I_G = 32 * 86;
     TItem t; int r = it, kb, nb;
-    if (r < I_IN) { kb = r / 344; nb = r % 344; t.N = DIN; t.K = DM; t.src = C.in[I_W_IN] + (size_t)l * DM * DIN; t.dst = (bf16*)(C.ws + WS_WIN) + (size_t)(32 * nb) * DM; }
-    else if ((r -= I_IN) < I_OUT) { kb = r / 128; nb = r % 128; t.N = DM; t.K = DM; t.src = C.in[I_W_OUT] + (size_t)l * DM * DM; t.dst = (bf16*)(C.ws + WS_WOUT) + (size_t)(32 * nb) * DM; }
-    else if ((r -= I_OUT) < I_G) { kb = r / 344; nb = r % 344; t.N = DFF; t.K = DM; t.src = C.in[I_W_GATE] + (size_t)l * DM * DFF; t.dst = (bf16*)(C.ws + WS_WGU) + (size_t)(256 * (nb >> 2) + 32 * (nb & 3)) * DM; }
-    else if ((r -= I_G) < I_G) { kb = r / 344; nb = r % 344; t.N = DFF; t.K = DM; t.src = C.in[I_W_UP] + (size_t)l * DM * DFF; t.dst = (bf16*)(C.ws + WS_WGU) + (size_t)(256 * (nb >> 2) + 128 + 32 * (nb & 3)) * DM; }
-    else { r -= I_G; kb = r / 128; nb = r % 128; t.N = DM; t.K = DFF; t.src = C.in[I_W_DOWN] + (size_t)l * DFF * DM; t.dst = (bf16*)(C.ws + WS_WDN) + (size_t)(32 * nb) * DFF; }
-    t.src += (size_t)(64 * kb) * t.N + 32 * nb; t.dst += 64 * kb;
-    const int rem = t.N - 32 * nb; t.nvalid = rem >= 32 ? 32 : (rem > 0 ? rem : 0);
+    if (r < I_IN) { kb = r / 86; nb = r % 86; t.N = DIN; t.K = DM; t.src = C.in[I_W_IN] + (size_t)l * DM * DIN; t.dst = (bf16*)(C.ws + WS_WIN) + (size_t)(128 * nb) * DM; }
+    else if ((r -= I_IN) < I_OUT) { kb = r / 32; nb = r % 32; t.N = DM; t.K = DM; t.src = C.in[I_W_OUT] + (size_t)l * DM * DM; t.dst = (bf16*)(C.ws + WS_WOUT) + (size_t)(128 * nb) * DM; }
+    else if ((r -= I_OUT) < I_G) { kb = r / 86; nb = r % 86; t.N = DFF; t.K = DM; t.src = C.in[I_W_GATE] + (size_t)l * DM * DFF; t.dst = (bf16*)(C.ws + WS_WGU) + (size_t)(256 * nb) * DM; }
+    else if ((r -= I_G) < I_G) { kb = r / 86; nb = r % 86; t.N = DFF; t.K = DM; t.src = C.in[I_W_UP] + (size_t)l * DM * DFF; t.dst = (bf16*)(C.ws + WS_WGU) + (size_t)(256 * nb + 128) * DM; }
+    else { r -= I_G; kb = r / 32; nb = r % 32; t.N = DM; t.K = DFF; t.src = C.in[I_W_DOWN] + (size_t)l * DFF * DM; t.dst = (bf16*)(C.ws + WS_WDN) + (size_t)(128 * nb) * DFF; }
+    t.src += (size_t)(128 * kb) * t.N + 128 * nb; t.dst += 128 * kb;
+    const int rem = t.N - 128 * nb; t.nvalid = rem >= 128 ? 128 : (rem > 0 ? rem : 0);
     return t;
 }
-__device__ __forceinline__ void titem_load(const TItem& t, float (&v)[32], int lane) {
-    const bool nv = (lane & 31) < t.nvalid; const float* p = t.src + (size_t)(lane >> 5) * t.N + (lane & 31);
-#pragma unroll
-    for (int i = 0; i < 32; ++i) v[i] = nv ? p[(size_t)(2 * i) * t.N] : 0.f;
-}
-__device__ __forceinline__ void titem_store(const TItem& t, const float (&v)[32], LAS float* scr, int lane) {
-#pragma unroll
-    for (int i = 0; i < 32; ++i) scr[(2 * i + (lane >> 5)) * 33 + (lane & 31)] = v[i];
-    LDS_WAIT(); asm volatile("" ::: "memory");
-    const int c = lane & 7;
-#pragma unroll
-    for (int j = 0; j < 4; ++j) { const int n = (lane >> 3) + 8 * j; const LAS float* s = scr + (8 * c) * 33 + n;
-        v4u o; o.x = pk2(s[0 * 33], s[1 * 33]); o.y = pk2(s[2 * 33], s[3 * 33]); o.z = pk2(s[4 * 33], s[5 * 33]); o.w = pk2(s[6 * 33], s[7 * 33]);
-        *(GAS v4u*)(t.dst + (size_t)n * t.K + 8 * c) = o; }
-    LDS_WAIT(); asm volatile("" ::: "memory");
+__device__ __forceinline__ void titem_load(const TItem& t, f32x4 (&v)[8], int wave, int lane) {
+    const bool nv = 4 * (lane & 31) < t.nvalid; const float* p = t.src + (size_t)(16 * wave + 2 * (lane >> 5)) * t.N + 4 * (lane & 31);
+#pragma unroll
+    for (int i = 0; i < 4; ++i) { v[2 * i] = nv ? *(const GAS f32x4*)(p + (size_t)(4 * i) * t.N) : (f32x4){0.f, 0.f, 0.f, 0.f}; v[2 * i + 1] = nv ? *(const GAS f32x4*)(p + (size_t)(4 * i + 1) * t.N) : (f32x4){0.f, 0.f, 0.f, 0.f}; }
+}
+__device__ __forceinline__ void titem_store(const TItem& t, const f32x4 (&v)[8], LAS unsigned* T, int tid, int wave, int lane) {
+    __syncthreads();
+    { const int kd = 8 * wave + (lane >> 5);
+#pragma unroll
+      for (int i = 0; i < 4; ++i)
+#pragma unroll
+          for (int e = 0; e < 4; ++e) T[(4 * (lane & 31) + e) * 65 + kd + 2 * i] = pg8::cvt_pk_bf16(v[2 * i][e], v[2 * i + 1][e]); }
+    __syncthreads();
+    const int ch = tid & 15;
+#pragma unroll
+    for (int ps = 0; ps < 4; ++ps) { const int n = 32 * ps + (tid >> 4); const LAS unsigned* s = T + n * 65 + 4 * ch;
+        v4u o; o.x = s[0]; o.y = s[1]; o.z = s[2]; o.w = s[3];
+        *(GAS v4u*)(t.dst + (size_t)n * t.K + 8 * ch) = o; }
 }
 __device__ __forceinline__ void convert_weights(Ctx& C, int l) {
-    LAS float* scr = (LAS float*)(C.lds + C.wave * 16384);
-    const int gw = C.bid * NWAVES + C.wave, NGW = C.G * NWAVES;
-    constexpr int NITEMS = 64 * 344 * 3 + 64 * 128 + 172 * 128;
-    int it = gw; if (it >= NITEMS) return;
-    TItem cur = titem_decode(C, l, it); float va[32], vb[32];
-    titem_load(cur, va, C.lane);
+    LAS unsigned* T = (LAS unsigned*)C.lds;
+    int it = C.bid; if (it >= CV_NITEMS) return;
+    TItem cur = titem_decode(C, l, it); f32x4 va[8], vb[8];
+    titem_load(cur, va, C.wave, C.lane);
     for (;;) {
-        int nx = it + NGW; TItem tn = cur; const bool hn = nx < NITEMS;
-        if (hn) { tn = titem_decode(C, l, nx); titem_load(tn, vb, C.lane); }
-        titem_store(cur, va, scr, C.lane);
+        int nx = it + C.G; TItem tn = cur; const bool hn = nx < CV_NITEMS;
+        if (hn) { tn = titem_decode(C, l, nx); titem_load(tn, vb, C.wave, C.lane); }
+        titem_store(cur, va, T, C.tid, C.wave, C.lane);
         if (!hn) break;
-        nx += NGW; const bool hn2 = nx < NITEMS; TItem t2 = tn;
-        if (hn2) { t2 = titem_decode(C, l, nx); titem_load(t2, va, C.lane); }
-        titem_store(tn, vb, scr, C.lane);
+        nx += C.G; const bool hn2 = nx < CV_NITEMS; TItem t2 = tn;
+        if (hn2) { t2 = titem_decode(C, l, nx); titem_load(t2, va, C.wave, C.lane); }
+        titem_store(tn, vb, T, C.tid, C.wave, C.lane);
         if (!hn2) break;
         cur = t2; it = nx;
     }
+    __syncthreads();
 }
 __device__ __forceinline__ void rmsnorm_row_bf16(const float* xrow, const float* w, bf16* orow, int lane) {
     const GAS f32x4* xr = (const GAS f32x4*)xrow + lane; const GAS f32x4* wr = (const GAS f32x4*)w + lane;
@@ -589,11 +592,10 @@
               float z = bgv;
 #pragma unroll
               for (int r4 = 0; r4 < 4; ++r4) { const f32x4 gv = *(const LAS f32x4*)(glr + t * 16 + 4 * r4); z += gv.x * wg[4 * r4] + gv.y * wg[4 * r4 + 1] + gv.z * wg[4 * r4 + 2] + gv.w * wg[4 * r4 + 3]; }
-              const float ls = fminf(z, 0.f) - log1pf(expf(-fabsf(z))); cum += ls * 0.0625f;
-              const float e = expf(cum);
-              QD[(row0 + t) * GLA_KT + tid] = (bf16)f2bf(qv * 0.08838834764831845f * e); KI[(row0 + t) * GLA_KT + tid] = (bf16)f2bf(kv / e);
+              const float ls = fminf(z, 0.f) - __logf(1.f + __expf(-fabsf(z))); cum += ls * 0.0625f;
+              QD[(row0 + t) * GLA_KT + tid] = (bf16)f2bf(qv * 0.08838834764831845f * __expf(cum)); KI[(row0 + t) * GLA_KT + tid] = (bf16)f2bf(kv * __expf(-cum));
           }
-          GDEC[(size_t)ck * GLA_KT + tid] = expf(cum);
+          GDEC[(size_t)ck * GLA_KT + tid] = __expf(cum);
       } }
 }
 
@@ -601,7 +603,7 @@
     const int h = unit & 3, ck = unit >> 2; const size_t row0 = (size_t)ck * GLA_L;
     const int tid = C.tid, lane = C.lane, w = C.wave, c = lane & 15, hq = lane >> 4;
     LAS unsigned char* KEimg = C.lds; LAS unsigned char* Vimg = C.lds + 64 * BI_STRIDE;
-    const bf16* PROJ = (const bf16*)(C.ws + WS_PROJ); const bf16* KI = (const bf16*)(C.ws + WS_KI); const float* GDEC = (const float*)(C.ws + WS_GDEC); float* GST = (float*)(C.ws + WS_GST);
+    const bf16* PROJ = (const bf16*)(C.ws + WS_PROJ); const bf16* KI = (const bf16*)(C.ws + WS_KI); const float* GDEC = (const float*)(C.ws + WS_GDEC); bf16* GST = (bf16*)(C.ws + WS_GST);
     __syncthreads();
     { const int cg = tid & 15; const f32x4 d0 = *(const GAS f32x4*)(GDEC + (size_t)ck * GLA_KT + h * 128 + 8 * cg), d1 = *(const GAS f32x4*)(GDEC + (size_t)ck * GLA_KT + h * 128 + 8 * cg + 4);
 #pragma unroll
@@ -618,14 +620,14 @@
     for (int ks = 0; ks < 2; ++ks) { const bf16x8 af = trfrag(KEimg, BI_STRIDE, 32 * ks + 8 * hq, 32 * ks + 8 * hq + 4, 16 * w, lane);
 #pragma unroll
         for (int nt = 0; nt < 16; ++nt) acc[nt] = mfma16(af, trfrag(Vimg, XI_STRIDE, 32 * ks + 8 * hq, 32 * ks + 8 * hq + 4, 16 * nt, lane), acc[nt]); }
-    float* gp = GST + (size_t)unit * 32768 + 16 * w + 4 * hq;
-#pragma unroll
-    for (int nt = 0; nt < 16; ++nt) *(GAS f32x4*)(gp + (size_t)(16 * nt + c) * 128) = acc[nt];
+    bf16* gp = GST + (size_t)unit * 32768 + 16 * w + 4 * hq;
+#pragma unroll
+    for (int nt = 0; nt < 16; ++nt) { v2u o; o.x = pk2(acc[nt].x, acc[nt].y); o.y = pk2(acc[nt].z, acc[nt].w); *(GAS v2u*)(gp + (size_t)(16 * nt + c) * 128) = o; }
 }
 
 __device__ __forceinline__ void scan_phase(Ctx& C) {
-    const float* GST = (const float*)(C.ws + WS_GST); bf16* GPV = (bf16*)(C.ws + WS_GPV); const float* GDEC = (const float*)(C.ws + WS_GDEC);
-    const float* ST = (const float*)(C.ws + WS_ST); bf16* PV = (bf16*)(C.ws + WS_PV); const float* DEC = (const float*)(C.ws + WS_DEC);
+    const bf16* GST = (const bf16*)(C.ws + WS_GST); bf16* GPV = (bf16*)(C.ws + WS_GPV); const float* GDEC = (const float*)(C.ws + WS_GDEC);
+    const bf16* ST = (const bf16*)(C.ws + WS_ST); bf16* PV = (bf16*)(C.ws + WS_PV); const float* DEC = (const float*)(C.ws + WS_DEC);
     constexpr int N_G = BATCH * 4 * 256 * 32, N_S = BATCH * SSD_H * 64 * 32;
     for (int it = C.bid * NTHR + C.tid; it < N_G + N_S; it += C.G * NTHR) {
         if (it < N_S) {
@@ -633,7 +635,7 @@
             f32x4 run = (f32x4){0.f, 0.f, 0.f, 0.f};
 #pragma unroll 8
             for (int c = 0; c < SSD_NC; ++c) { const size_t u = (size_t)(b * SSD_NC + c) * SSD_H + h; const size_t off = u * 8192 + p * 128 + 4 * n4;
-                const f32x4 x = *(const GAS f32x4*)(ST + off); const float d = DEC[u];
+                const v2u xr = *(const GAS v2u*)(ST + off); const f32x4 x = (f32x4){bflo(xr.x), bfhi(xr.x), bflo(xr.y), bfhi(xr.y)}; const float d = DEC[u];
                 v2u o; o.x = pk2(run.x, run.y); o.y = pk2(run.z, run.w); *(GAS v2u*)(PV + off) = o;
                 run = run * d + x; }
         } else {
@@ -641,25 +643,37 @@
             f32x4 run = (f32x4){0.f, 0.f, 0.f, 0.f};
 #pragma unroll 8
             for (int c = 0; c < GLA_NC; ++c) { const size_t ck = (size_t)(b * GLA_NC + c); const size_t off = (ck * 4 + h) * 32768 + v * 128 + 4 * k4;
-                const f32x4 x = *(const GAS f32x4*)(GST + off); const f32x4 d = *(const GAS f32x4*)(GDEC + ck * GLA_KT + h * 128 + 4 * k4);
+                const v2u xr = *(const GAS v2u*)(GST + off); const f32x4 x = (f32x4){bflo(xr.x), bfhi(xr.x), bflo(xr.y), bfhi(xr.y)}; const f32x4 d = *(const GAS f32x4*)(GDEC + ck * GLA_KT + h * 128 + 4 * k4);
                 v2u o; o.x = pk2(run.x, run.y); o.y = pk2(run.z, run.w); *(GAS v2u*)(GPV + off) = o;
                 run = run * d + x; }
         }
     }
 }
 
+constexpr int GC3_GP_OFF = 64 * XI_STRIDE, GC3_XCH_OFF = GC3_GP_OFF + 256 * BI_STRIDE;
 __device__ __forceinline__ void gla_c3_unit(Ctx& C, int l, int unit) {
     const int h = unit & 3, ck = unit >> 2; const size_t row0 = (size_t)ck * GLA_L;
     const int tid = C.tid, lane = C.lane, w = C.wave, c = lane & 15, hq = lane >> 4;
-    LAS unsigned char* Vimg = C.lds; LAS float* xch = (LAS float*)(C.lds + 64 * XI_STRIDE);
+    LAS unsigned char* Vimg = C.lds; LAS unsigned char* GPimg = C.lds + GC3_GP_OFF; LAS float* xch = (LAS float*)(C.lds + GC3_XCH_OFF);
     const bf16* PROJ = (const bf16*)(C.ws + WS_PROJ); const bf16* QD = (const bf16*)(C.ws + WS_QD); const bf16* KI = (const bf16*)(C.ws + WS_KI); const bf16* GPV = (const bf16*)(C.ws + WS_GPV); bf16* Y = (bf16*)(C.ws + WS_Y);
-    __syncthreads();
-#pragma unroll
-    for (int it = 0; it < 4; ++it) { const int idx = tid + NTHR * it, t = idx >> 5, cg = idx & 31; *(LAS v4u*)(Vimg + t * XI_STRIDE + 16 * cg) = *(const GAS v4u*)(PROJ + (row0 + t) * DINP + C_GV + h * 256 + 8 * cg); }
-    const int lt = w >> 1, vh = w & 1;
+    const int lt = w >> 1, vh = w & 1; const size_t row = row0 + 16 * lt + c;
+    __syncthreads();
+    { const bf16* gpv = GPV + (size_t)unit * 32768;
+      v4u tv[4], tg[8];
+#pragma unroll
+      for (int it = 0; it < 4; ++it) { const int idx = tid + NTHR * it, t = idx >> 5, cg = idx & 31; tv[it] = *(const GAS v4u*)(PROJ + (row0 + t) * DINP + C_GV + h * 256 + 8 * cg); }
+#pragma unroll
+      for (int it = 0; it < 8; ++it) { const int idx = tid + NTHR * it; tg[it] = *(const GAS v4u*)(gpv + (size_t)idx * 8); }
+#pragma unroll
+      for (int it = 0; it < 4; ++it) { const int idx = tid + NTHR * it, t = idx >> 5, cg = idx & 31; *(LAS v4u*)(Vimg + t * XI_STRIDE + 16 * cg) = tv[it]; }
+#pragma unroll
+      for (int it = 0; it < 8; ++it) { const int idx = tid + NTHR * it, v = idx >> 4, cg = idx & 15; *(LAS v4u*)(GPimg + v * BI_STRIDE + 16 * cg) = tg[it]; } }
     bf16x8 qf[4];
 #pragma unroll
     for (int ks = 0; ks < 4; ++ks) qf[ks] = gfrag(QD + row0 * GLA_KT + h * 128, GLA_KT, 16 * lt, 32 * ks, lane);
+    v2u ggv[8];
+#pragma unroll
+    for (int vt = 0; vt < 8; ++vt) ggv[vt] = *(const GAS v2u*)(PROJ + row * DINP + C_GG + h * 256 + 16 * (8 * vh + vt) + 4 * hq);
     f32x4 att[4];
 #pragma unroll
     for (int st = 0; st < 4; ++st) { f32x4 a = (f32x4){0.f, 0.f, 0.f, 0.f};
@@ -674,11 +688,10 @@
     f32x4 oacc[8];
 #pragma unroll
     for (int vt = 0; vt < 8; ++vt) oacc[vt] = (f32x4){0.f, 0.f, 0.f, 0.f};
-    const bf16* gpv = GPV + (size_t)unit * 32768;
 #pragma unroll
     for (int ks = 0; ks < 4; ++ks)
 #pragma unroll
-        for (int vt = 0; vt < 8; ++vt) oacc[vt] = mfma16(gfrag(gpv, 128, 16 * (8 * vh + vt), 32 * ks, lane), qf[ks], oacc[vt]);
+        for (int vt = 0; vt < 8; ++vt) oacc[vt] = mfma16(*(const LAS bf16x8*)(GPimg + (16 * (8 * vh + vt) + c) * BI_STRIDE + (32 * ks + 8 * hq) * 2), qf[ks], oacc[vt]);
 #pragma unroll
     for (int ks2 = 0; ks2 < 2; ++ks2) { const bf16x8 pf = pack8(att[2 * ks2], att[2 * ks2 + 1]);
 #pragma unroll
@@ -691,9 +704,8 @@
     __syncthreads();
     const float rstd = 1.f / sqrtf((xch[w * 16 + c] + xch[(w ^ 1) * 16 + c]) * (1.f / 256.f) + EPS);
     const float* gla_norm = C.in[I_GLA_NORM] + (size_t)l * 256;
-    const size_t row = row0 + 16 * lt + c;
-#pragma unroll
-    for (int vt = 0; vt < 8; ++vt) { const int v0 = 16 * (8 * vh + vt) + 4 * hq; const f32x4 gn = *(const GAS f32x4*)(gla_norm + v0); const v2u gg = *(const GAS v2u*)(PROJ + row * DINP + C_GG + h * 256 + v0);
+#pragma unroll
+    for (int vt = 0; vt < 8; ++vt) { const int v0 = 16 * (8 * vh + vt) + 4 * hq; const f32x4 gn = *(const GAS f32x4*)(gla_norm + v0); const v2u gg = ggv[vt];
         const f32x4 o = oacc[vt]; v2u ow; ow.x = pk2(o.x * rstd * gn.x * silu_f(bflo(gg.x)), o.y * rstd * gn.y * silu_f(bfhi(gg.x))); ow.y = pk2(o.z * rstd * gn.z * silu_f(bflo(gg.y)), o.w * rstd * gn.w * silu_f(bfhi(gg.y)));
         *(GAS v2u*)(Y + row * DM + 3072 + h * 256 + v0) = ow; }
 }
@@ -703,7 +715,7 @@
     const int tid = C.tid, lane = C.lane, w = C.wave, c = lane & 15, hq = lane >> 4;
     LAS float* acs = (LAS float*)C.lds; LAS float* dts = acs + 512;
     LAS unsigned char* XWimg = C.lds + 4096; LAS unsigned char* Bimg = C.lds + 4096 + 128 * XI_STRIDE;
-    const bf16* XBC = (const bf16*)(C.ws + WS_XBC); const float* DT = (const float*)(C.ws + WS_DT); const float* ACS = (const float*)(C.ws + WS_ACS); float* ST = (float*)(C.ws + WS_ST);
+    const bf16* XBC = (const bf16*)(C.ws + WS_XBC); const float* DT = (const float*)(C.ws + WS_DT); const float* ACS = (const float*)(C.ws + WS_ACS); bf16* ST = (bf16*)(C.ws + WS_ST);
     __syncthreads();
     { const int t = tid >> 2, hh = tid & 3; acs[tid] = ACS[(row0 + t) * SSD_H + 4 * g + hh]; dts[tid] = DT[(row0 + t) * SSD_H + 4 * g + hh]; }
     __syncthreads();
@@ -724,24 +736,36 @@
         const bf16x8 x0 = trfrag(XWimg, XI_STRIDE, r0, r0 + 4, hh * 64 + 32 * ph, lane), x1 = trfrag(XWimg, XI_STRIDE, r0, r0 + 4, hh * 64 + 32 * ph + 16, lane);
 #pragma unroll
         for (int mt = 0; mt < 8; ++mt) { const bf16x8 bf = trfrag(Bimg, BI_STRIDE, r0, r0 + 4, 16 * mt, lane); acc[mt][0] = mfma16(bf, x0, acc[mt][0]); acc[mt][1] = mfma16(bf, x1, acc[mt][1]); } }
-    float* sp = ST + ((size_t)bc * SSD_H + 4 * g + hh) * 8192 + 4 * hq;
+    bf16* sp = ST + ((size_t)bc * SSD_H + 4 * g + hh) * 8192 + 4 * hq;
 #pragma unroll
     for (int mt = 0; mt < 8; ++mt)
 #pragma unroll
-        for (int pt = 0; pt < 2; ++pt) *(GAS f32x4*)(sp + (size_t)(32 * ph + 16 * pt + c) * 128 + 16 * mt) = acc[mt][pt];
-}
-
+        for (int pt = 0; pt < 2; ++pt) { v2u o; o.x = pk2(acc[mt][pt].x, acc[mt][pt].y); o.y = pk2(acc[mt][pt].z, acc[mt][pt].w); *(GAS v2u*)(sp + (size_t)(32 * ph + 16 * pt + c) * 128 + 16 * mt) = o; }
+}
+
+constexpr int SC3_X_OFF = 4096, SC3_PV_OFF = SC3_X_OFF + 128 * XI_STRIDE, SC3_PV_HEAD = 64 * BI_STRIDE;
+static_assert(SC3_PV_OFF + 4 * SC3_PV_HEAD <= MISC_OFF && GC3_XCH_OFF + 512 <= MISC_OFF, "mixer LDS maps");
 __device__ __forceinline__ void ssd_c3_unit(Ctx& C, int l, int unit) {
     const int g = unit & 7, bc = unit >> 3; const size_t row0 = (size_t)bc * SSD_L;
     const int tid = C.tid, lane = C.lane, w = C.wave, c = lane & 15, hq = lane >> 4;
     LAS float* acs = (LAS float*)C.lds; LAS float* dts = acs + 512;
-    LAS unsigned char* Ximg = C.lds + 4096;
+    LAS unsigned char* Ximg = C.lds + SC3_X_OFF; LAS unsigned char* PVimg = C.lds + SC3_PV_OFF;
     const bf16* PROJ = (const bf16*)(C.ws + WS_PROJ); const bf16* XBC = (const bf16*)(C.ws + WS_XBC); const float* DT = (const float*)(C.ws + WS_DT); const float* ACS = (const float*)(C.ws + WS_ACS);
     const bf16* PV = (const bf16*)(C.ws + WS_PV); bf16* Y = (bf16*)(C.ws + WS_Y);
-    __syncthreads();
-    { const int t = tid >> 2, hh = tid & 3; acs[tid] = ACS[(row0 + t) * SSD_H + 4 * g + hh]; dts[tid] = DT[(row0 + t) * SSD_H + 4 * g + hh]; }
-#pragma unroll
-    for (int it = 0; it < 8; ++it) { const int idx = tid + NTHR * it, t = idx >> 5, cg = idx & 31; *(LAS v4u*)(Ximg + t * XI_STRIDE + 16 * cg) = *(const GAS v4u*)(XBC + (row0 + t) * SSD_CD + g * 256 + 8 * cg); }
+    const int tl = 16 * w + c; const size_t row = row0 + tl;
+    __syncthreads();
+    { const int t = tid >> 2, hh = tid & 3; const float a0 = ACS[(row0 + t) * SSD_H + 4 * g + hh], d0 = DT[(row0 + t) * SSD_H + 4 * g + hh];
+      const bf16* pvb = PV + ((size_t)bc * SSD_H + 4 * g) * 8192;
+      v4u tx[8], tp[8];
+#pragma unroll
+      for (int it = 0; it < 8; ++it) { const int idx = tid + NTHR * it, t2 = idx >> 5, cg = idx & 31; tx[it] = *(const GAS v4u*)(XBC + (row0 + t2) * SSD_CD + g * 256 + 8 * cg); }
+#pragma unroll
+      for (int it = 0; it < 8; ++it) { const int idx = tid + NTHR * it; tp[it] = *(const GAS v4u*)(pvb + (size_t)idx * 8); }
+      acs[tid] = a0; dts[tid] = d0;
+#pragma unroll
+      for (int it = 0; it < 8; ++it) { const int idx = tid + NTHR * it, t2 = idx >> 5, cg = idx & 31; *(LAS v4u*)(Ximg + t2 * XI_STRIDE + 16 * cg) = tx[it]; }
+#pragma unroll
+      for (int it = 0; it < 8; ++it) { const int idx = tid + NTHR * it, pr = idx >> 4, cg = idx & 15; *(LAS v4u*)(PVimg + pr * BI_STRIDE + 16 * cg) = tp[it]; } }
     bf16x8 cf[4];
 #pragma unroll
     for (int ks = 0; ks < 4; ++ks) cf[ks] = gfrag(XBC + row0 * SSD_CD + 3072 + g * 128, SSD_CD, 16 * w, 32 * ks, lane);
@@ -754,20 +778,21 @@
         }
         cb[st] = a; }
     __syncthreads();
-    const int tl = 16 * w + c; const size_t row = row0 + tl;
     float* YT = (float*)(C.ws + WS_ST) + row * SSD_W + g * 256;
     float ssq = 0.f;
 #pragma nounroll
     for (int hh = 0; hh < 4; ++hh) {
+        v2u zz[4];
+#pragma unroll
+        for (int pt = 0; pt < 4; ++pt) zz[pt] = *(const GAS v2u*)(PROJ + row * DINP + C_Z + g * 256 + hh * 64 + 16 * pt + 4 * hq);
         const float acs_l = acs[tl * 4 + hh], el = __expf(acs_l);
-        const bf16* pv = PV + ((size_t)bc * SSD_H + 4 * g + hh) * 8192;
         f32x4 ya[4];
 #pragma unroll
         for (int pt = 0; pt < 4; ++pt) ya[pt] = (f32x4){0.f, 0.f, 0.f, 0.f};
 #pragma unroll
         for (int ks = 0; ks < 4; ++ks)
 #pragma unroll
-            for (int pt = 0; pt < 4; ++pt) ya[pt] = mfma16(gfrag(pv, 128, 16 * pt, 32 * ks, lane), cf[ks], ya[pt]);
+            for (int pt = 0; pt < 4; ++pt) ya[pt] = mfma16(*(const LAS bf16x8*)(PVimg + (hh * 64 + 16 * pt + c) * BI_STRIDE + (32 * ks + 8 * hq) * 2), cf[ks], ya[pt]);
 #pragma unroll
         for (int pt = 0; pt < 4; ++pt) ya[pt] = ya[pt] * el;
 #pragma unroll
@@ -786,8 +811,8 @@
         }
         const float Dh = C.in[I_SSD_D][l * SSD_H + 4 * g + hh];
 #pragma unroll
-        for (int pt = 0; pt < 4; ++pt) { const int col = hh * 64 + 16 * pt + 4 * hq; const v2u xw = *(const LAS v2u*)(Ximg + tl * XI_STRIDE + col * 2); const v2u zz = *(const GAS v2u*)(PROJ + row * DINP + C_Z + g * 256 + col);
-            f32x4 v; v.x = (ya[pt].x + Dh * bflo(xw.x)) * silu_f(bflo(zz.x)); v.y = (ya[pt].y + Dh * bfhi(xw.x)) * silu_f(bfhi(zz.x)); v.z = (ya[pt].z + Dh * bflo(xw.y)) * silu_f(bflo(zz.y)); v.w = (ya[pt].w + Dh * bfhi(xw.y)) * silu_f(bfhi(zz.y));
+        for (int pt = 0; pt < 4; ++pt) { const int col = hh * 64 + 16 * pt + 4 * hq; const v2u xw = *(const LAS v2u*)(Ximg + tl * XI_STRIDE + col * 2); const v2u z2 = zz[pt];
+            f32x4 v; v.x = (ya[pt].x + Dh * bflo(xw.x)) * silu_f(bflo(z2.x)); v.y = (ya[pt].y + Dh * bfhi(xw.x)) * silu_f(bfhi(z2.x)); v.z = (ya[pt].z + Dh * bflo(xw.y)) * silu_f(bflo(z2.y)); v.w = (ya[pt].w + Dh * bfhi(xw.y)) * silu_f(bfhi(z2.y));
             *(GAS f32x4*)(YT + col) = v; ssq += (v.x * v.x + v.y * v.y) + (v.z * v.z + v.w * v.w); }
     }
     ssq = xsum4(ssq);
@@ -839,7 +864,7 @@
     C.G = gridDim.x; C.bid = blockIdx.x;
     C.in = args.in; C.out = args.out; C.ws = args.ws;
     volatile LAS unsigned* MISC = (volatile LAS unsigned*)(C.lds + MISC_OFF);
-    for (int u = C.tid; u < (LDS_BYTES - RING_BYTES) / 4; u += NTHR) ((LAS unsigned*)(C.lds + RING_BYTES))[u] = 0u;
+    for (int u = C.tid; u < (LDS_BYTES - MISC_OFF) / 4; u += NTHR) ((LAS unsigned*)(C.lds + MISC_OFF))[u] = 0u;
     __syncthreads();
     gu32* ctl = (gu32*)(args.ws + WS_CTL);
     XcdBarrier bar = xcd_barrier_post((unsigned*)(ctl + CW_BAR) + args.li * XCD_BAR_WORDS, MISC + 8);
```

After: 12.28 ms. 2.8% less time.
